# Kernel tuning notes

Hardware: AMD Instinct MI355X
Metric: run time of the kernel (lower is better)

The kernel has to match this reference:

```python
"""Hybrid decoder block: parallel token mixers with sigmoid-gated merge (Griffin-style).

Per layer:
  h      = RMSNorm(x)
  proj   = h @ W_in    (one combined projection; columns split among all head groups and gates)
  A      = dilated sliding-window softmax attention, 3 head groups with (window, dilation)
           (128,1), (512,4), (2048,16); QK-norm, NoPE; group outputs merged per head slot
           weighted by their softmax denominators (LongNet mixture)
  B      = gated linear attention (GLA), chunked, low-rank forget gates, head norm + swish output gate
  mix    = sigmoid(g_A) * (A @ W_A) + sigmoid(g_B) * (B @ W_B)
  x      = x + mix @ W_out
  x      = x + relu(RMSNorm(x) @ W_up)^2 @ W_down
Inputs: x (BATCH, SEQ, D_MODEL) float32 plus per-layer parameters stacked on a leading DEPTH axis.
Output: (BATCH, SEQ, D_MODEL).
"""
import jax, jax.numpy as jnp
from jax import lax
import numpy as np

D_MODEL = 1024
BATCH = 2
SEQ = 8192
DEPTH = 1

ATTN_GROUPS = ((128, 1), (512, 4), (2048, 16))
ATTN_HEADS_PER_GROUP = 8
ATTN_HEAD_DIM = 64
ATTN_BLOCK = 128
N_ATTN_HEADS = len(ATTN_GROUPS) * ATTN_HEADS_PER_GROUP
ATTN_QKV_WIDTH = 3 * N_ATTN_HEADS * ATTN_HEAD_DIM
ATTN_OUT = ATTN_HEADS_PER_GROUP * ATTN_HEAD_DIM

GLA_HEADS = 4
GLA_DK = D_MODEL // 2
GLA_DV = D_MODEL
GLA_HK = GLA_DK // GLA_HEADS
GLA_HV = GLA_DV // GLA_HEADS
GLA_GATE_RANK = 16
GLA_TAU = 16.0
GLA_CHUNK = 64

D_FF = 4 * D_MODEL

N_BRANCHES = 2
EPS = 1e-6

_IN_SIZES = (ATTN_QKV_WIDTH, GLA_DK, GLA_DK, GLA_DV, GLA_DV, GLA_GATE_RANK, N_BRANCHES * D_MODEL)
D_IN = sum(_IN_SIZES)
_IN_OFFSETS = tuple(int(v) for v in np.cumsum(_IN_SIZES)[:-1])


def rms_norm(x, g):
    xf = x.astype(jnp.float32)
    y = xf * lax.rsqrt(jnp.mean(jnp.square(xf), axis=-1, keepdims=True) + EPS)
    return (y * g.astype(jnp.float32)).astype(x.dtype)


def _dilated_group(q, k, v, window, dilation):
    """Causal dilated sliding-window attention for one head group.
    q,k,v: [B, S, H, E]. Query t attends to keys t - j*dilation, j = 0..window//dilation.
    Keys are gathered by stride: positions with equal residue mod dilation form a subsequence,
    on which the pattern is a banded causal window of window//dilation + 1 keys.
    Returns output [B, S, H, E] (float32) and log softmax denominator [B, S, H]."""
    b, s, h, e = q.shape
    n_back = window // dilation
    blk = ATTN_BLOCK
    assert n_back <= blk
    seg = dilation * blk
    s_pad = -(-s // seg) * seg
    L = s_pad // dilation
    nb = L // blk

    def to_blocks(t):
        t = jnp.pad(t, ((0, 0), (0, s_pad - s), (0, 0), (0, 0)))
        t = t.reshape(b, L, dilation, h, e).transpose(0, 2, 3, 1, 4)
        return t.reshape(b, dilation, h, nb, blk, e)

    def with_prev(t):
        prev = jnp.pad(t[:, :, :, :-1], ((0, 0), (0, 0), (0, 0), (1, 0), (0, 0), (0, 0)))
        return jnp.concatenate([prev, t], axis=4)

    qb, kb, vb = to_blocks(q), to_blocks(k), to_blocks(v)
    kw, vw = with_prev(kb), with_prev(vb)
    scores = jnp.einsum('bdhnqe,bdhnke->bdhnqk', qb, kw).astype(jnp.float32) * (e ** -0.5)
    qi = jnp.arange(blk)[:, None]
    ki = jnp.arange(2 * blk)[None, :]
    dist = blk + qi - ki
    first = (jnp.arange(nb) == 0)[:, None, None]
    valid = (dist >= 0) & (dist <= n_back) & ~(first & (ki < blk))
    scores = jnp.where(valid, scores, -jnp.inf)
    mx = jnp.max(scores, axis=-1, keepdims=True)
    p = jnp.exp(scores - mx)
    den = jnp.sum(p, axis=-1, keepdims=True)
    o = jnp.einsum('bdhnqk,bdhnke->bdhnqe', p, vw.astype(jnp.float32)) / den
    lse = (mx + jnp.log(den))[..., 0]
    o = o.reshape(b, dilation, h, L, e).transpose(0, 3, 1, 2, 4).reshape(b, s_pad, h, e)[:, :s]
    lse = lse.reshape(b, dilation, h, L).transpose(0, 3, 1, 2).reshape(b, s_pad, h)[:, :s]
    return o, lse


def dilated_attention(q, k, v, gq, gk):
    """q,k,v: [B, S, N_ATTN_HEADS, E]; head groups are contiguous blocks of ATTN_HEADS_PER_GROUP heads.
    Head slot i of every group is merged: sum_g w_g * o_g with w_g = s_g / sum_g' s_g' (s = softmax
    denominator). Returns [B, S, ATTN_OUT]."""
    b, s = q.shape[:2]
    q = rms_norm(q, gq)
    k = rms_norm(k, gk)
    outs, lses = [], []
    for gi, (window, dilation) in enumerate(ATTN_GROUPS):
        sl = slice(gi * ATTN_HEADS_PER_GROUP, (gi + 1) * ATTN_HEADS_PER_GROUP)
        o, l = _dilated_group(q[:, :, sl], k[:, :, sl], v[:, :, sl], window, dilation)
        outs.append(o)
        lses.append(l)
    wts = jax.nn.softmax(jnp.stack(lses, axis=0), axis=0)
    o = jnp.sum(wts[..., None] * jnp.stack(outs, axis=0), axis=0)
    return o.reshape(b, s, ATTN_OUT).astype(v.dtype)


def gated_linear_attention(q, k, v, log_a):
    """GLA recurrence S_t = diag(a_t) S_{t-1} + k_t^T v_t, o_t = q_t S_t, in chunked form.
    q,k,log_a: [B, S, H, HK]; v: [B, S, H, HV]. Returns [B, S, H, HV]."""
    b, s, h, dk = q.shape
    dv = v.shape[-1]
    c = GLA_CHUNK
    n = s // c

    def chunks(t):
        return t.reshape(b, n, c, h, t.shape[-1]).transpose(1, 0, 3, 2, 4).astype(jnp.float32)

    qc = chunks(q) * (dk ** -0.5)
    kc, vc, ac = chunks(k), chunks(v), chunks(log_a)
    causal = jnp.tril(jnp.ones((c, c), dtype=bool))[:, :, None]

    def step(state, inp):
        qt, kt, vt, at = inp
        bcum = jnp.cumsum(at, axis=2)
        o_inter = jnp.einsum('bhtk,bhkv->bhtv', qt * jnp.exp(bcum), state)
        diff = bcum[:, :, :, None, :] - bcum[:, :, None, :, :]
        decay = jnp.exp(jnp.where(causal, diff, -jnp.inf))
        attn = jnp.einsum('bhtk,bhsk,bhtsk->bhts', qt, kt, decay)
        o_intra = jnp.einsum('bhts,bhsv->bhtv', attn, vt)
        blast = bcum[:, :, -1:, :]
        state = (jnp.exp(blast[:, :, 0, :])[..., None] * state
                 + jnp.einsum('bhsk,bhsv->bhkv', kt * jnp.exp(blast - bcum), vt))
        return state, o_inter + o_intra

    state0 = jnp.zeros((b, h, dk, dv), jnp.float32)
    _, o = lax.scan(step, state0, (qc, kc, vc, ac))
    return o.transpose(1, 0, 3, 2, 4).reshape(b, s, h, dv).astype(v.dtype)


def setup_inputs(seed: int = 0) -> dict:
    key = jax.random.key(seed)
    ks = jax.random.split(key, 16)
    f32 = jnp.float32

    def dense(k, fan_in, fan_out):
        return jax.random.normal(k, (DEPTH, fan_in, fan_out), f32) * fan_in ** -0.5

    def gain(k, n):
        return 1.0 + 0.02 * jax.random.normal(k, (DEPTH, n), f32)

    return {
        'x': jax.random.normal(ks[0], (BATCH, SEQ, D_MODEL), f32),
        'norm1_g': gain(ks[1], D_MODEL),
        'w_in': dense(ks[2], D_MODEL, D_IN),
        'attn_q_norm_g': gain(ks[3], ATTN_HEAD_DIM),
        'attn_k_norm_g': gain(ks[4], ATTN_HEAD_DIM),
        'gla_gate_up': dense(ks[5], GLA_GATE_RANK, GLA_DK),
        'gla_gate_bias': 0.1 * jax.random.normal(ks[6], (DEPTH, GLA_DK), f32),
        'gla_out_norm_g': gain(ks[7], GLA_HV),
        'branch_gate_bias': 0.1 * jax.random.normal(ks[8], (DEPTH, N_BRANCHES * D_MODEL), f32),
        'w_attn_branch': dense(ks[9], ATTN_OUT, D_MODEL),
        'w_gla_branch': dense(ks[10], GLA_DV, D_MODEL),
        'w_out': dense(ks[11], D_MODEL, D_MODEL),
        'norm2_g': gain(ks[12], D_MODEL),
        'w_ff_up': dense(ks[13], D_MODEL, D_FF),
        'w_ff_down': dense(ks[14], D_FF, D_MODEL),
    }


def reference(x, norm1_g, w_in, attn_q_norm_g, attn_k_norm_g, gla_gate_up, gla_gate_bias,
              gla_out_norm_g, branch_gate_bias, w_attn_branch, w_gla_branch, w_out,
              norm2_g, w_ff_up, w_ff_down):
    b, s, _ = x.shape
    for l in range(DEPTH):
        h = rms_norm(x, norm1_g[l])
        proj = jnp.einsum('bsd,de->bse', h, w_in[l])
        p_attn, p_q, p_k, p_v, p_r, p_a, p_gate = jnp.split(proj, _IN_OFFSETS, axis=-1)

        qkv = p_attn.reshape(b, s, 3, N_ATTN_HEADS, ATTN_HEAD_DIM)
        o_attn = dilated_attention(qkv[:, :, 0], qkv[:, :, 1], qkv[:, :, 2],
                                   attn_q_norm_g[l], attn_k_norm_g[l])

        gate_logits = (p_a @ gla_gate_up[l] + gla_gate_bias[l]).astype(jnp.float32)
        log_a = jax.nn.log_sigmoid(gate_logits) / GLA_TAU
        o_gla = gated_linear_attention(
            p_q.reshape(b, s, GLA_HEADS, GLA_HK),
            p_k.reshape(b, s, GLA_HEADS, GLA_HK),
            p_v.reshape(b, s, GLA_HEADS, GLA_HV),
            log_a.reshape(b, s, GLA_HEADS, GLA_HK))
        o_gla = rms_norm(o_gla, gla_out_norm_g[l]).reshape(b, s, GLA_DV) * jax.nn.silu(p_r)

        gates = jax.nn.sigmoid(p_gate + branch_gate_bias[l]).reshape(b, s, N_BRANCHES, D_MODEL)
        mixed = (gates[:, :, 0] * (o_attn @ w_attn_branch[l])
                 + gates[:, :, 1] * (o_gla @ w_gla_branch[l]))
        x = x + mixed @ w_out[l]

        h2 = rms_norm(x, norm2_g[l])
        x = x + jnp.square(jax.nn.relu(h2 @ w_ff_up[l])) @ w_ff_down[l]
    return x
```

## Files before the change

### kernel.hip

```cpp
#include <hip/hip_runtime.h>
#include <hip/hip_cooperative_groups.h>
#include <cstdio>
#include <cstdint>
#include <cmath>
namespace cg = cooperative_groups;
namespace pg8 {
#define PG8_LAS __attribute__((address_space(3)))
typedef unsigned short bf16_t;
typedef short bf16x8 __attribute__((ext_vector_type(8)));
typedef float f32x4 __attribute__((ext_vector_type(4)));
typedef unsigned u32x4 __attribute__((ext_vector_type(4)));
constexpr int BM = 256, BK = 64, HALF = 128, HTB = HALF * BK * 2  , STAGE_BYTES = 8 * HTB, NXCD = 8, WGM = 8;

__host__ __device__ __forceinline__ int lds_byte(int r, int c) { const int st = (r >> 4) * 2 + (c >> 5), rr = r & 15, cc = c & 31, ob = rr * 64 + cc * 2; return st * 1024 + (ob ^ (((ob >> 9) & 1) << 5)); }
__host__ __device__ __forceinline__ void stage_rc(int b, int& R, int& C) { const int st = b / 1024, sb = b % 1024, swz = sb ^ (((sb >> 9) & 1) << 5); R = (st >> 1) * 16 + swz / 64; C = (st & 1) * 32 + (swz % 64) / 2; }
__host__ __device__ __forceinline__ int perm32(int rho) { const int n = rho >> 4, i = rho & 15; return 8 * (i >> 2) + 4 * n + (i & 3); }

struct Unit { int pm, pn; };
struct Gemm { const bf16_t* A; const bf16_t* Bt; int M, N, K; };

struct StaticOrder {
    int nM, nN, nwg, G, c;
    __host__ __device__ void init(int M, int N, int G_, int c_) { nM = M / BM; nN = N / BM; nwg = nM * nN; G = G_; c = c_; }
    __host__ __device__ bool next(int i, Unit& u) const {
        const long L = (long)i * G + c; if (L >= nwg) return false;
        int wgid = (int)L; { const int q = nwg / NXCD, r = nwg % NXCD, xcd = wgid % NXCD, off = wgid / NXCD; wgid = (xcd < r ? xcd * (q + 1) : r * (q + 1) + (xcd - r) * q) + off; }
        const int nig = WGM * nN, gid = wgid / nig, fm = gid * WGM, gsz = (nM - fm) < WGM ? (nM - fm) : WGM;
        u.pm = fm + ((wgid % nig) % gsz); u.pn = (wgid % nig) / gsz; return true;
    }
    __device__ __forceinline__ void a_ready(const Unit&) const {}
    __device__ __forceinline__ void done(const Unit&) const {}
};
typedef float f32x2 __attribute__((ext_vector_type(2)));
typedef __bf16 bf16x2_cv __attribute__((ext_vector_type(2)));
__device__ __forceinline__ unsigned cvt_pk_bf16(float lo, float hi) { const f32x2 v = {lo, hi}; const bf16x2_cv b = __builtin_convertvector(v, bf16x2_cv); return __builtin_bit_cast(unsigned, b); }
__device__ __forceinline__ float bflo(unsigned w) { return __uint_as_float(w << 16); }
__device__ __forceinline__ float bfhi(unsigned w) { return __uint_as_float(w & 0xffff0000u); }
__device__ __forceinline__ void unpack8(const u32x4 w, float (&f)[8]) { f[0] = bflo(w.x); f[1] = bfhi(w.x); f[2] = bflo(w.y); f[3] = bfhi(w.y); f[4] = bflo(w.z); f[5] = bfhi(w.z); f[6] = bflo(w.w); f[7] = bfhi(w.w); }
__device__ __forceinline__ u32x4 pack8(const float (&v)[8]) { u32x4 w; w.x = cvt_pk_bf16(v[0], v[1]); w.y = cvt_pk_bf16(v[2], v[3]); w.z = cvt_pk_bf16(v[4], v[5]); w.w = cvt_pk_bf16(v[6], v[7]); return w; }
__device__ __forceinline__ float fsigmoid(float x) { return 1.0f / (1.0f + __expf(-x)); }

struct EpiProj {
    static constexpr bool PERM = true, AFTER_DRAIN = false;
    bf16_t* proj; bf16_t* vt; bf16_t* gates; const float* r1; const float* gbias;
    __device__ __forceinline__ void operator()(const f32x4 (&acc)[2][2][4][2], const Unit& u, int wr, int wc, int fr_in, int fq_in) const {
        int fr = fr_in, fq = fq_in; asm volatile("" : "+v"(fr), "+v"(fq));
        const int ct = u.pn; const int row0 = u.pm * BM + wr * 64 + fr; const int cl = wc * 32 + 8 * fq;
#pragma unroll
        for (int ai = 0; ai < 2; ++ai)
#pragma unroll
            for (int m = 0; m < 4; ++m) {
                const int row = row0 + ai * HALF + m * 16; const float rs = r1[row];
#pragma unroll
                for (int bj = 0; bj < 2; ++bj) {
                    const f32x4 v0 = acc[ai][bj][m][0] * rs, v1 = acc[ai][bj][m][1] * rs;
                    float v[8] = {v0[0], v0[1], v0[2], v0[3], v1[0], v1[1], v1[2], v1[3]};
                    const int c = cl + bj * HALF;
                    if (ct < 22) { *(u32x4*)(proj + (size_t)row * 6656 + ct * 256 + c) = pack8(v); }
                    else if (ct < 26) { const u32x4 w = pack8(v); bf16_t* p = vt + (size_t)((ct - 22) * 256 + c) * 8192 + row;
                        p[0] = (bf16_t)(w.x & 0xffffu); p[8192] = (bf16_t)(w.x >> 16); p[2 * 8192] = (bf16_t)(w.y & 0xffffu); p[3 * 8192] = (bf16_t)(w.y >> 16);
                        p[4 * 8192] = (bf16_t)(w.z & 0xffffu); p[5 * 8192] = (bf16_t)(w.z >> 16); p[6 * 8192] = (bf16_t)(w.w & 0xffffu); p[7 * 8192] = (bf16_t)(w.w >> 16); }
                    else if (ct < 30) {
#pragma unroll
                        for (int i = 0; i < 8; ++i) v[i] = v[i] * fsigmoid(v[i]);
                        *(u32x4*)(proj + (size_t)row * 6656 + (ct - 4) * 256 + c) = pack8(v); }
                    else { const int gc = (ct - 30) * 256 + c; const f32x4 b0 = *(const f32x4*)(gbias + gc), b1 = *(const f32x4*)(gbias + gc + 4);
                        const float bb[8] = {b0[0], b0[1], b0[2], b0[3], b1[0], b1[1], b1[2], b1[3]};
#pragma unroll
                        for (int i = 0; i < 8; ++i) v[i] = fsigmoid(v[i] + bb[i]);
                        *(u32x4*)(gates + (size_t)row * 2048 + gc) = pack8(v); }
                }
            }
    }
};
struct EpiBranch {
    static constexpr bool PERM = true, AFTER_DRAIN = false;
    bf16_t* mixed; const bf16_t* gates; int goff; int add;
    __device__ __forceinline__ void operator()(const f32x4 (&acc)[2][2][4][2], const Unit& u, int wr, int wc, int fr_in, int fq_in) const {
        int fr = fr_in, fq = fq_in; asm volatile("" : "+v"(fr), "+v"(fq));
        const int row0 = u.pm * BM + wr * 64 + fr; const int cl = u.pn * BM + wc * 32 + 8 * fq;
#pragma unroll
        for (int ai = 0; ai < 2; ++ai)
#pragma unroll
            for (int m = 0; m < 4; ++m) {
                const int row = row0 + ai * HALF + m * 16;
#pragma unroll
                for (int bj = 0; bj < 2; ++bj) {
                    const int c = cl + bj * HALF; float g[8], v[8];
                    unpack8(*(const u32x4*)(gates + (size_t)row * 2048 + goff + c), g);
                    const f32x4 v0 = acc[ai][bj][m][0], v1 = acc[ai][bj][m][1];
                    v[0] = v0[0] * g[0]; v[1] = v0[1] * g[1]; v[2] = v0[2] * g[2]; v[3] = v0[3] * g[3]; v[4] = v1[0] * g[4]; v[5] = v1[1] * g[5]; v[6] = v1[2] * g[6]; v[7] = v1[3] * g[7];
                    if (add) { float t[8]; unpack8(*(const u32x4*)(mixed + (size_t)row * 1024 + c), t);
#pragma unroll
                        for (int i = 0; i < 8; ++i) v[i] += t[i]; }
                    *(u32x4*)(mixed + (size_t)row * 1024 + c) = pack8(v);
                }
            }
    }
};
struct EpiOut1 {
    static constexpr bool PERM = true, AFTER_DRAIN = false;
    const float* x; float* out; bf16_t* x1b; float* ss2;
    __device__ __forceinline__ void operator()(const f32x4 (&acc)[2][2][4][2], const Unit& u, int wr, int wc, int fr_in, int fq_in) const {
        int fr = fr_in, fq = fq_in; asm volatile("" : "+v"(fr), "+v"(fq));
        const int row0 = u.pm * BM + wr * 64 + fr; const int cl = u.pn * BM + wc * 32 + 8 * fq;
#pragma unroll
        for (int ai = 0; ai < 2; ++ai)
#pragma unroll
            for (int m = 0; m < 4; ++m) {
                const int row = row0 + ai * HALF + m * 16; float ssq = 0.f;
#pragma unroll
                for (int bj = 0; bj < 2; ++bj) {
                    const size_t off = (size_t)row * 1024 + cl + bj * HALF;
                    const f32x4 o0 = *(const f32x4*)(x + off) + acc[ai][bj][m][0], o1 = *(const f32x4*)(x + off + 4) + acc[ai][bj][m][1];
                    *(f32x4*)(out + off) = o0; *(f32x4*)(out + off + 4) = o1;
                    const float v[8] = {o0[0], o0[1], o0[2], o0[3], o1[0], o1[1], o1[2], o1[3]};
                    *(u32x4*)(x1b + off) = pack8(v);
#pragma unroll
                    for (int i = 0; i < 8; ++i) ssq += v[i] * v[i];
                }
                ssq += __shfl_xor(ssq, 16); ssq += __shfl_xor(ssq, 32);
                if (fq == 0) ss2[(size_t)row * 16 + u.pn * 4 + wc] = ssq;
            }
    }
};
struct EpiUp {
    static constexpr bool PERM = true, AFTER_DRAIN = false;
    bf16_t* U; const float* ss2;
    __device__ __forceinline__ void operator()(const f32x4 (&acc)[2][2][4][2], const Unit& u, int wr, int wc, int fr_in, int fq_in) const {
        int fr = fr_in, fq = fq_in; asm volatile("" : "+v"(fr), "+v"(fq));
        const int row0 = u.pm * BM + wr * 64 + fr; const int cl = u.pn * BM + wc * 32 + 8 * fq;
#pragma unroll
        for (int ai = 0; ai < 2; ++ai)
#pragma unroll
            for (int m = 0; m < 4; ++m) {
                const int row = row0 + ai * HALF + m * 16;
                const f32x4* sp = (const f32x4*)(ss2 + (size_t)row * 16); const f32x4 s0 = sp[0], s1 = sp[1], s2 = sp[2], s3 = sp[3];
                const float s = ((s0[0] + s0[1]) + (s0[2] + s0[3])) + ((s1[0] + s1[1]) + (s1[2] + s1[3])) + ((s2[0] + s2[1]) + (s2[2] + s2[3])) + ((s3[0] + s3[1]) + (s3[2] + s3[3]));
                const float rs = 1.0f / sqrtf(s * (1.0f / 1024.0f) + 1e-6f);
#pragma unroll
                for (int bj = 0; bj < 2; ++bj) {
                    const f32x4 v0 = acc[ai][bj][m][0] * rs, v1 = acc[ai][bj][m][1] * rs;
                    float v[8] = {v0[0], v0[1], v0[2], v0[3], v1[0], v1[1], v1[2], v1[3]};
#pragma unroll
                    for (int i = 0; i < 8; ++i) { const float r = fmaxf(v[i], 0.f); v[i] = r * r; }
                    *(u32x4*)(U + (size_t)row * 4096 + cl + bj * HALF) = pack8(v);
                }
            }
    }
};
struct EpiDown {
    static constexpr bool PERM = true, AFTER_DRAIN = false;
    float* out;
    __device__ __forceinline__ void operator()(const f32x4 (&acc)[2][2][4][2], const Unit& u, int wr, int wc, int fr_in, int fq_in) const {
        int fr = fr_in, fq = fq_in; asm volatile("" : "+v"(fr), "+v"(fq));
        const int row0 = u.pm * BM + wr * 64 + fr; const int cl = u.pn * BM + wc * 32 + 8 * fq;
#pragma unroll
        for (int ai = 0; ai < 2; ++ai)
#pragma unroll
            for (int m = 0; m < 4; ++m) {
                const int row = row0 + ai * HALF + m * 16;
#pragma unroll
                for (int bj = 0; bj < 2; ++bj) {
                    const size_t off = (size_t)row * 1024 + cl + bj * HALF;
                    const f32x4 o0 = *(const f32x4*)(out + off) + acc[ai][bj][m][0], o1 = *(const f32x4*)(out + off + 4) + acc[ai][bj][m][1];
                    *(f32x4*)(out + off) = o0; *(f32x4*)(out + off + 4) = o1;
                }
            }
    }
};
template <class Epi, class Sched, bool ALIGN_EPI = false, bool SP2 = false>
__device__ __forceinline__ void gemm_phase(PG8_LAS unsigned char* lds, const Gemm g, const Sched& S, const Epi& E) {
    int tid_l = threadIdx.x; asm volatile("" : "+v"(tid_l));
    const int tid = tid_l, wid = __builtin_amdgcn_readfirstlane(tid >> 6), lane = tid & 63, wr = wid >> 2, wc = wid & 3, fr = lane & 15, fq = lane >> 4;
    const int K = g.K, nt = K / BK;
    unsigned voffA[2], voffB[2];
#pragma unroll
    for (int i = 0; i < 2; ++i) { int R, C; stage_rc(tid * 16 + i * 8192, R, C); const int Rb = Epi::PERM ? ((R & ~31) + perm32(R & 31)) : R;
        voffA[i] = (unsigned)(R * K + C) * 2u; voffB[i] = (unsigned)(Rb * K + C) * 2u; }
    const size_t kstep = (size_t)(BK * 2);
    const size_t hstep = (size_t)HALF * K * 2;
    const size_t tstep = 2 * hstep;
    const unsigned ldsw = (unsigned)wid * 1024u;
    const int aoff = lds_byte(wr * 64 + fr, fq * 8), boff = lds_byte(wc * 32 + fr, fq * 8);
#define PG8_SA(b, h) (((b) * 2 + (h)) * HTB)
#define PG8_SB(b, h) ((4 + (b) * 2 + (h)) * HTB)
#define PG8_STAGE(bufoff, gbase, voff) do { _Pragma("unroll") for (int _i = 0; _i < 2; ++_i) \
        __builtin_amdgcn_global_load_lds((const unsigned*)((const char*)(gbase) + (voff)[_i]), (PG8_LAS unsigned*)(lds + (bufoff) + ldsw + _i * 8192), 16, 0, 0); } while (0)
#define PG8_LDA(dst, b, h) do { _Pragma("unroll") for (int m = 0; m < 4; ++m) _Pragma("unroll") for (int k = 0; k < 2; ++k) dst[m][k] = *(const PG8_LAS bf16x8*)(lds + PG8_SA(b, h) + aoff + m * 2048 + k * 1024); } while (0)
#define PG8_LDB(dst, b, h) do { _Pragma("unroll") for (int n = 0; n < 2; ++n) _Pragma("unroll") for (int k = 0; k < 2; ++k) dst[n][k] = *(const PG8_LAS bf16x8*)(lds + PG8_SB(b, h) + boff + n * 2048 + k * 1024); } while (0)
#define PG8_MMA(ai, bj, At, Bt) do { __builtin_amdgcn_s_setprio(1); _Pragma("unroll") for (int m = 0; m < 4; ++m) _Pragma("unroll") for (int n = 0; n < 2; ++n) _Pragma("unroll") for (int k = 0; k < 2; ++k) \
        acc[ai][bj][m][n] = __builtin_amdgcn_mfma_f32_16x16x32_bf16(Bt[n][k], At[m][k], acc[ai][bj][m][n], 0, 0, 0); __builtin_amdgcn_s_setprio(0); } while (0)
#define PG8_WAIT_V(n) asm volatile("s_waitcnt vmcnt(" #n ")" ::: "memory")
#define PG8_WAIT_L(n) asm volatile("s_waitcnt lgkmcnt(" #n ")" ::: "memory")
#define PG8_BAR __builtin_amdgcn_s_barrier()
#define PG8_SCHED __builtin_amdgcn_sched_barrier(0)
    Unit cur, nxt; int ui = 0;
    if (!S.next(0, cur)) return;
    f32x4 acc[2][2][4][2];
#pragma unroll
    for (int a = 0; a < 2; ++a)
#pragma unroll
        for (int b = 0; b < 2; ++b)
#pragma unroll
            for (int m = 0; m < 4; ++m)
#pragma unroll
                for (int n = 0; n < 2; ++n) acc[a][b][m][n] = (f32x4){0.f, 0.f, 0.f, 0.f};
    bf16x8 At[4][2], B0[2][2], B1[2][2];
    const char* cA = (const char*)g.A + (size_t)cur.pm * tstep; const char* cB = (const char*)g.Bt + (size_t)cur.pn * tstep;
    S.a_ready(cur);
    if constexpr (SP2) {
        PG8_STAGE(PG8_SB(0, 0), cB, voffB); PG8_STAGE(PG8_SB(0, 1), cB + hstep, voffB); PG8_STAGE(PG8_SA(0, 0), cA, voffA); PG8_STAGE(PG8_SA(0, 1), cA + hstep, voffA);
        if (wr == 1) PG8_BAR;
        PG8_WAIT_V(2); PG8_BAR;
        PG8_STAGE(PG8_SB(1, 0), cB + kstep, voffB); PG8_STAGE(PG8_SA(1, 0), cA + kstep, voffA); PG8_STAGE(PG8_SB(1, 1), cB + hstep + kstep, voffB);
        PG8_WAIT_V(6); PG8_BAR;
    } else {
        PG8_STAGE(PG8_SB(0, 0), cB, voffB); PG8_STAGE(PG8_SA(0, 0), cA, voffA); PG8_STAGE(PG8_SB(0, 1), cB + hstep, voffB); PG8_STAGE(PG8_SA(0, 1), cA + hstep, voffA);
        if (wr == 1) PG8_BAR;
        PG8_WAIT_V(4); PG8_BAR;
        PG8_STAGE(PG8_SB(1, 0), cB + kstep, voffB); PG8_STAGE(PG8_SA(1, 0), cA + kstep, voffA); PG8_STAGE(PG8_SB(1, 1), cB + hstep + kstep, voffB);
        PG8_WAIT_V(6); PG8_BAR;
    }
    for (;;) {
        const bool has_next = S.next(ui + 1, nxt);
        const char* nA = has_next ? (const char*)g.A + (size_t)nxt.pm * tstep : cA; const char* nB = has_next ? (const char*)g.Bt + (size_t)nxt.pn * tstep : cB;
        for (int t = 0; t < nt; t += 2) {
            const bool last = (t == nt - 2);
            const char* a1 = cA + (size_t)(t + 1) * kstep;
            const char* a2 = last ? nA : cA + (size_t)(t + 2) * kstep; const char* b2 = last ? nB : cB + (size_t)(t + 2) * kstep;
            const char* a3 = a2 + kstep; const char* b3 = b2 + kstep;
            if (last && has_next) S.a_ready(nxt);
            if constexpr (SP2) {
            PG8_LDB(B0, 0, 0); PG8_LDB(B1, 0, 1); PG8_SCHED; PG8_LDA(At, 0, 0); PG8_STAGE(PG8_SA(1, 1), a1 + hstep, voffA);
            PG8_WAIT_V(8); PG8_WAIT_L(0); PG8_BAR; PG8_MMA(0, 0, At, B0); PG8_MMA(0, 1, At, B1); PG8_BAR; PG8_SCHED;
            PG8_LDA(At, 0, 1); PG8_STAGE(PG8_SB(0, 0), b2, voffB); PG8_STAGE(PG8_SB(0, 1), b2 + hstep, voffB); PG8_STAGE(PG8_SA(0, 0), a2, voffA);
            PG8_WAIT_V(8); PG8_WAIT_L(0); PG8_BAR; PG8_MMA(1, 0, At, B0); PG8_MMA(1, 1, At, B1); PG8_BAR; PG8_SCHED;
            PG8_LDB(B0, 1, 0); PG8_LDB(B1, 1, 1); PG8_SCHED; PG8_LDA(At, 1, 0); PG8_STAGE(PG8_SA(0, 1), a2 + hstep, voffA);
            PG8_WAIT_V(8); PG8_WAIT_L(0); PG8_BAR; PG8_MMA(0, 0, At, B0); PG8_MMA(0, 1, At, B1); PG8_BAR; PG8_SCHED;
            PG8_LDA(At, 1, 1); PG8_STAGE(PG8_SB(1, 0), b3, voffB); PG8_STAGE(PG8_SB(1, 1), b3 + hstep, voffB); PG8_STAGE(PG8_SA(1, 0), a3, voffA);
            PG8_WAIT_V(8); PG8_WAIT_L(0); PG8_BAR; PG8_MMA(1, 0, At, B0); PG8_MMA(1, 1, At, B1); PG8_BAR; PG8_SCHED;
            } else {
            PG8_LDB(B0, 0, 0); PG8_SCHED; PG8_LDA(At, 0, 0); PG8_STAGE(PG8_SA(1, 1), a1 + hstep, voffA);
            PG8_WAIT_L(8); PG8_BAR; PG8_WAIT_L(0); PG8_MMA(0, 0, At, B0); PG8_BAR; PG8_SCHED;
            PG8_LDB(B1, 0, 1); PG8_STAGE(PG8_SB(0, 0), b2, voffB);
            PG8_BAR; PG8_WAIT_L(0); PG8_MMA(0, 1, At, B1); PG8_BAR;
            PG8_LDA(At, 0, 1); PG8_STAGE(PG8_SA(0, 0), a2, voffA);
            PG8_BAR; PG8_WAIT_L(0); PG8_MMA(1, 0, At, B0); PG8_BAR; PG8_SCHED;
            PG8_STAGE(PG8_SB(0, 1), b2 + hstep, voffB);
            PG8_WAIT_V(6); PG8_BAR; PG8_MMA(1, 1, At, B1); PG8_BAR;
            PG8_LDB(B0, 1, 0); PG8_SCHED; PG8_LDA(At, 1, 0); PG8_STAGE(PG8_SA(0, 1), a2 + hstep, voffA);
            PG8_WAIT_L(8); PG8_BAR; PG8_WAIT_L(0); PG8_MMA(0, 0, At, B0); PG8_BAR; PG8_SCHED;
            PG8_LDB(B1, 1, 1); PG8_STAGE(PG8_SB(1, 0), b3, voffB);
            PG8_BAR; PG8_WAIT_L(0); PG8_MMA(0, 1, At, B1); PG8_BAR;
            PG8_LDA(At, 1, 1); PG8_STAGE(PG8_SA(1, 0), a3, voffA);
            PG8_BAR; PG8_WAIT_L(0); PG8_MMA(1, 0, At, B0); PG8_BAR; PG8_SCHED;
            PG8_STAGE(PG8_SB(1, 1), b3 + hstep, voffB);
            PG8_WAIT_V(6); PG8_BAR; PG8_MMA(1, 1, At, B1); PG8_BAR;
            }
        }
        if constexpr (ALIGN_EPI) { if (wr == 0) PG8_BAR; }
        if constexpr (!Epi::AFTER_DRAIN) { E(acc, cur, wr, wc, fr, fq); S.done(cur); }
        if (!has_next) break;
#pragma unroll
        for (int a = 0; a < 2; ++a)
#pragma unroll
            for (int b = 0; b < 2; ++b)
#pragma unroll
                for (int m = 0; m < 4; ++m)
#pragma unroll
                    for (int n = 0; n < 2; ++n) acc[a][b][m][n] = (f32x4){0.f, 0.f, 0.f, 0.f};
        cur = nxt; cA = nA; cB = nB; ++ui;
        if constexpr (ALIGN_EPI) { if (wr == 1) PG8_BAR; }
    }
    PG8_WAIT_V(0);
    if constexpr (!ALIGN_EPI) { if (wr == 0) PG8_BAR; }
    PG8_BAR;
    if constexpr (Epi::AFTER_DRAIN) { E.fused(acc, cur, wr, wc, fr, fq, lds, wid, lane); S.done(cur); }
#undef PG8_SA
#undef PG8_SB
#undef PG8_STAGE
#undef PG8_LDA
#undef PG8_LDB
#undef PG8_MMA
#undef PG8_WAIT_V
#undef PG8_WAIT_L
#undef PG8_BAR
#undef PG8_SCHED
}
}
#define LAS __attribute__((address_space(3)))
#define GAS __attribute__((address_space(1)))
typedef unsigned short bf16;
typedef unsigned v4u __attribute__((ext_vector_type(4)));
typedef float f32x4 __attribute__((ext_vector_type(4)));
constexpr int NWAVES = 8, NTHREADS = 512;
constexpr int SEQ = 8192, DM = 1024, MTOK = 16384, DIN = 9744, N1 = 9728, PLD = 6656, FF = 4096;
constexpr float EPS = 1e-6f;
constexpr size_t MiB = 1u << 20;
constexpr size_t WS_WIN = 1 * MiB, WS_WA = 20 * MiB, WS_WB = 21 * MiB, WS_WO = 23 * MiB, WS_WUP = 25 * MiB, WS_WDN = 33 * MiB;
constexpr size_t WS_XB = 41 * MiB, WS_PROJ = 73 * MiB, WS_VT = 177 * MiB, WS_A1 = 193 * MiB, WS_A2 = 209 * MiB;
constexpr size_t WS_R1 = 241 * MiB, WS_PA = 242 * MiB, WS_SS2 = 243 * MiB, WS_MISC = 244 * MiB;
constexpr size_t WS_MIXED = 73 * MiB, WS_U = 73 * MiB, WS_END = 256 * MiB;
constexpr int LDS_BYTES = 155648, LDS_BARST = 155584;
constexpr size_t WS_BAR = 0;

__device__ __forceinline__ float bf2f(bf16 h) { return __uint_as_float(((unsigned)h) << 16); }
__device__ __forceinline__ unsigned f2bf(float f) { unsigned u = __builtin_bit_cast(unsigned, f); return (u + 0x7fffu + ((u >> 16) & 1u)) >> 16; }
__device__ __forceinline__ unsigned pk2(float lo, float hi) { return f2bf(lo) | (f2bf(hi) << 16); }
__device__ __forceinline__ float wave_sum(float v) {
#pragma unroll
    for (int o = 1; o < 64; o <<= 1) v += __shfl_xor(v, o);
    return v;
}
__device__ __forceinline__ float log_sigmoid(float x) { return fminf(x, 0.f) - log1pf(__expf(-fabsf(x))); }

#ifndef REPMASK
#define REPMASK 0
#endif
struct Args { const float* in[15]; float* out; unsigned char* ws; int ph_lo, ph_hi, rep, pad; };

__device__ __forceinline__ void p0_transpose_item(const float* W, int ldw, int srccol0, const float* kscale, int kmask, float cscale,
                                                  bf16* WT, int K, int dstrow0, int k0, LAS float* scr, int lane) {
    float v[32];
    const GAS float* wp = (const GAS float*)W + (size_t)(k0 + (lane >> 5)) * ldw + srccol0 + (lane & 31);
#pragma unroll
    for (int i = 0; i < 32; ++i) v[i] = wp[(size_t)(2 * i) * ldw];
    const int c = lane & 7;
    f32x4 s0 = (f32x4){cscale, cscale, cscale, cscale}, s1 = s0;
    if (kscale) { const int kb = (k0 + 8 * c) & kmask; s0 = *(const GAS f32x4*)((const GAS float*)kscale + kb) * cscale; s1 = *(const GAS f32x4*)((const GAS float*)kscale + kb + 4) * cscale; }
#pragma unroll
    for (int i = 0; i < 32; ++i) scr[(2 * i + (lane >> 5)) * 33 + (lane & 31)] = v[i];
    asm volatile("s_waitcnt lgkmcnt(0)" ::: "memory");
#pragma unroll
    for (int j = 0; j < 4; ++j) { const int n = (lane >> 3) + 8 * j; const LAS float* s = scr + (8 * c) * 33 + n;
        v4u o; o.x = pk2(s[0 * 33] * s0[0], s[1 * 33] * s0[1]); o.y = pk2(s[2 * 33] * s0[2], s[3 * 33] * s0[3]); o.z = pk2(s[4 * 33] * s1[0], s[5 * 33] * s1[1]); o.w = pk2(s[6 * 33] * s1[2], s[7 * 33] * s1[3]);
        *(GAS v4u*)((GAS bf16*)WT + (size_t)(dstrow0 + n) * K + k0 + 8 * c) = o; }
    asm volatile("s_waitcnt lgkmcnt(0)" ::: "memory");
}

#define XB_TMO      128
#define XB_XCNT(j)  (256  + 64 * (j))
#define XB_XSUB(j)  (1280 + 64 * (j))
#define XB_XGEN(j)  (2304 + 64 * (j))
#define XB_TOP      3328
#define XB_TOPGEN   3392
#define XCD_BAR_WORDS 3456
#define XB_SPIN_CAP (1u << 18)

__device__ __forceinline__ unsigned xb_ld(unsigned* p)              { return __hip_atomic_load(p, __ATOMIC_RELAXED, __HIP_MEMORY_SCOPE_AGENT); }
__device__ __forceinline__ unsigned xb_add(unsigned* p, unsigned v) { return __hip_atomic_fetch_add(p, v, __ATOMIC_RELAXED, __HIP_MEMORY_SCOPE_AGENT); }
__device__ __forceinline__ unsigned xb_xcc_id() { return (unsigned)__builtin_amdgcn_s_getreg((3 << 11) | 20) & 0xFu; }
#define XB_SPIN(cond, bar) do { unsigned _sp = 0; while (cond) { __builtin_amdgcn_s_sleep(1); \
    if ((++_sp & 255u) == 0u) { if (xb_ld(&(bar)[XB_TMO])) break; if (_sp > XB_SPIN_CAP) { atomicAdd(&(bar)[XB_TMO], 1u); break; } } } } while (0)

struct XcdBarrier {
    unsigned* bar; unsigned x;
    volatile LAS unsigned* st;
};

__device__ __forceinline__ XcdBarrier xcd_barrier_post(unsigned* bar, volatile LAS unsigned* st) {
    XcdBarrier b; b.bar = bar; b.x = xb_xcc_id(); b.st = st;
    if (threadIdx.x == 0) (void)xb_add(&bar[XB_XCNT(b.x)], 1u);
    return b;
}
__device__ __forceinline__ void xcd_barrier_complete(unsigned* bar, unsigned x, unsigned& nloc, unsigned& nx) {
    const unsigned G = gridDim.x * gridDim.y * gridDim.z;
    unsigned sum, cnt, mine, sp = 0u;
    for (;;) {
        sum = 0u; cnt = 0u; mine = 0u;
#pragma unroll
        for (unsigned j = 0; j < 16; ++j) { const unsigned c = xb_ld(&bar[XB_XCNT(j)]); sum += c; cnt += (c > 0u) ? 1u : 0u; mine = (j == x) ? c : mine; }
        if (sum == G) break;
        __builtin_amdgcn_s_sleep(1);
        if ((++sp & 255u) == 0u) { if (xb_ld(&bar[XB_TMO])) break; if (sp > XB_SPIN_CAP) { atomicAdd(&bar[XB_TMO], 1u); break; } }
    }
    nloc = mine > 0u ? mine : 1u; nx = cnt > 0u ? cnt : 1u;
}

__device__ __forceinline__ void xcd_barrier(const XcdBarrier& b) {
    asm volatile("s_waitcnt vmcnt(0)" ::: "memory");
    __syncthreads();
    if (threadIdx.x == 0) {
        unsigned* bar = b.bar;
        __builtin_amdgcn_s_waitcnt(0);
        unsigned nloc = b.st[0], nx = b.st[1];
        if (nloc == 0u) { xcd_barrier_complete(bar, b.x, nloc, nx); b.st[0] = nloc; b.st[1] = nx; }
        const unsigned old = xb_add(&bar[XB_XSUB(b.x)], 1u);
        const unsigned gen = old / nloc;
        if (old + 1u == (gen + 1u) * nloc) {
            __builtin_amdgcn_fence(__ATOMIC_RELEASE, "agent");
            asm volatile("s_waitcnt vmcnt(0)" ::: "memory");
            const unsigned og = xb_add(&bar[XB_TOP], 1u);
            const unsigned tg = og / nx;
            if (og + 1u == (tg + 1u) * nx) xb_add(&bar[XB_TOPGEN], 1u);
            else XB_SPIN(xb_ld(&bar[XB_TOPGEN]) == tg, bar);
            __builtin_amdgcn_fence(__ATOMIC_ACQUIRE, "agent");
            xb_add(&bar[XB_XGEN(b.x)], 1u);
            asm volatile("s_waitcnt vmcnt(0)" ::: "memory");
        } else {
            XB_SPIN(xb_ld(&bar[XB_XGEN(b.x)]) == gen, bar);
            __builtin_amdgcn_fence(__ATOMIC_ACQUIRE, "agent");
            asm volatile("s_waitcnt vmcnt(0)" ::: "memory");
        }
    }
    __syncthreads();
}

typedef short bf16x8_t __attribute__((ext_vector_type(8)));
typedef short s16x4_t __attribute__((ext_vector_type(4)));
constexpr int AT_PITCH = 144;
constexpr int AT_KL = 0, AT_VL = 256 * AT_PITCH;
constexpr int N_ATT_ITEMS = 1536;
struct AttnRegs { v4u k[4], v[4], q[2]; };
__device__ __forceinline__ void attn_decode(int it, int& g, int& slot, int& d, int& r, int& n) {
    g = it >> 9; const int rem = it & 511; slot = rem & 7; const int rest = rem >> 3; const int sh = 2 * g; d = 1 << sh; r = rest >> (6 - sh); n = rest & ((64 >> sh) - 1);
}
__device__ __forceinline__ void attn_prefetch(AttnRegs& R, const bf16* PROJ_, int it, int tid, int wave, int lane) {
    int g, slot, d, r, n; attn_decode(it, g, slot, d, r, n); const int hd = g * 8 + slot; const int c = tid & 7;
#pragma unroll
    for (int p = 0; p < 4; ++p) { const int row = p * 64 + (tid >> 3); const int sp = (n - 1) * 128 + row;
        if (n > 0 || p >= 2) { const GAS bf16* base = (const GAS bf16*)PROJ_ + (size_t)(sp * d + r) * PLD + hd * 64 + c * 8; R.k[p] = *(const GAS v4u*)(base + 1536); R.v[p] = *(const GAS v4u*)(base + 3072); }
        else { R.k[p] = (v4u){0u, 0u, 0u, 0u}; R.v[p] = (v4u){0u, 0u, 0u, 0u}; } }
    const int fr = lane & 15, fq = lane >> 4; const GAS bf16* qb = (const GAS bf16*)PROJ_ + (size_t)((n * 128 + 16 * wave + fr) * d + r) * PLD + hd * 64 + 8 * fq;
    R.q[0] = *(const GAS v4u*)(qb); R.q[1] = *(const GAS v4u*)(qb + 32);
}
__device__ __forceinline__ void attn_stage(const AttnRegs& R, LAS unsigned char* lds, const float (&gkr)[8], int tid) {
    const int c = tid & 7;
#pragma unroll
    for (int p = 0; p < 4; ++p) { const int row = p * 64 + (tid >> 3); float f[8]; pg8::unpack8(R.k[p], f); float ss = 0.f;
#pragma unroll
        for (int i = 0; i < 8; ++i) ss += f[i] * f[i];
        ss += __shfl_xor(ss, 1); ss += __shfl_xor(ss, 2); ss += __shfl_xor(ss, 4);
        const float rs = 1.0f / sqrtf(ss * (1.0f / 64.0f) + EPS);
#pragma unroll
        for (int i = 0; i < 8; ++i) f[i] = f[i] * rs * gkr[i];
        *(LAS v4u*)(lds + AT_KL + row * AT_PITCH + c * 16) = pg8::pack8(f);
        *(LAS v4u*)(lds + AT_VL + row * AT_PITCH + c * 16) = R.v[p]; }
}
__device__ __forceinline__ void attn_compute(const AttnRegs& R, LAS unsigned char* lds, bf16* PROJ_, float* ML_, const float (&gqr)[16], int it, int wave, int lane, bool do_store) {
    int g, slot, d, r, n; attn_decode(it, g, slot, d, r, n); const int hd = g * 8 + slot;
    const int fr = lane & 15, fq = lane >> 4, w = wave;
    float qf[16]; { float t0[8], t1[8]; pg8::unpack8(R.q[0], t0); pg8::unpack8(R.q[1], t1);
#pragma unroll
        for (int i = 0; i < 8; ++i) { qf[i] = t0[i]; qf[8 + i] = t1[i]; } }
    float ss = 0.f;
#pragma unroll
    for (int i = 0; i < 16; ++i) ss += qf[i] * qf[i];
    ss += __shfl_xor(ss, 16); ss += __shfl_xor(ss, 32);
    const float qs = (1.0f / sqrtf(ss * (1.0f / 64.0f) + EPS)) * (0.125f * 1.4426950408889634f);
    bf16x8_t qa[2];
    { float t0[8], t1[8];
#pragma unroll
      for (int i = 0; i < 8; ++i) { t0[i] = qf[i] * qs * gqr[i]; t1[i] = qf[8 + i] * qs * gqr[8 + i]; }
      qa[0] = __builtin_bit_cast(bf16x8_t, pg8::pack8(t0)); qa[1] = __builtin_bit_cast(bf16x8_t, pg8::pack8(t1)); }
    f32x4 sc[9];
#pragma unroll
    for (int kti = 0; kti < 9; ++kti) { f32x4 acc = (f32x4){0.f, 0.f, 0.f, 0.f}; const LAS unsigned char* kp = lds + AT_KL + ((w + kti) * 16 + fr) * AT_PITCH + fq * 16;
#pragma unroll
        for (int ks = 0; ks < 2; ++ks) { const bf16x8_t kf = *(const LAS bf16x8_t*)(kp + ks * 64); acc = __builtin_amdgcn_mfma_f32_16x16x32_bf16(kf, qa[ks], acc, 0, 0, 0); }
        sc[kti] = acc; if (kti % 3 == 2) __builtin_amdgcn_sched_barrier(0); }
    float mx = -INFINITY;
#pragma unroll
    for (int j = 0; j < 4; ++j) { if (4 * fq + j < fr) sc[0][j] = -INFINITY; if (4 * fq + j > fr) sc[8][j] = -INFINITY; }
#pragma unroll
    for (int kti = 0; kti < 9; ++kti) { if (n == 0 && w + kti < 8) sc[kti] = (f32x4){-INFINITY, -INFINITY, -INFINITY, -INFINITY};
#pragma unroll
        for (int j = 0; j < 4; ++j) mx = fmaxf(mx, sc[kti][j]); }
    mx = fmaxf(mx, __shfl_xor(mx, 16)); mx = fmaxf(mx, __shfl_xor(mx, 32));
    float den = 0.f;
#pragma unroll
    for (int kti = 0; kti < 9; ++kti)
#pragma unroll
        for (int j = 0; j < 4; ++j) { const float pv = __builtin_amdgcn_exp2f(sc[kti][j] - mx); sc[kti][j] = pv; den += pv; }
    den += __shfl_xor(den, 16); den += __shfl_xor(den, 32);
    __builtin_amdgcn_sched_barrier(0);
    f32x4 o[4];
#pragma unroll
    for (int et = 0; et < 4; ++et) o[et] = (f32x4){0.f, 0.f, 0.f, 0.f};
    const int q_ = (lane >> 2) & 3, p_ = lane & 3;
#pragma unroll
    for (int kk = 0; kk < 5; ++kk) { const int kt0 = w + 2 * kk, kt1 = (kk < 4) ? kt0 + 1 : kt0;
        v4u aw; aw.x = pg8::cvt_pk_bf16(sc[2 * kk][0], sc[2 * kk][1]); aw.y = pg8::cvt_pk_bf16(sc[2 * kk][2], sc[2 * kk][3]);
        if (kk < 4) { aw.z = pg8::cvt_pk_bf16(sc[(kk < 4) ? 2 * kk + 1 : 0][0], sc[(kk < 4) ? 2 * kk + 1 : 0][1]); aw.w = pg8::cvt_pk_bf16(sc[(kk < 4) ? 2 * kk + 1 : 0][2], sc[(kk < 4) ? 2 * kk + 1 : 0][3]); } else { aw.z = 0u; aw.w = 0u; }
        const bf16x8_t af = __builtin_bit_cast(bf16x8_t, aw);
        const LAS unsigned char* v0 = lds + AT_VL + (kt0 * 16 + 4 * fq + q_) * AT_PITCH + p_ * 8; const LAS unsigned char* v1 = lds + AT_VL + (kt1 * 16 + 4 * fq + q_) * AT_PITCH + p_ * 8;
#pragma unroll
        for (int et = 0; et < 4; ++et) {
            const s16x4_t lo = __builtin_bit_cast(s16x4_t, __builtin_amdgcn_ds_read_tr16_b64_v4i16((LAS s16x4_t*)(v0 + et * 32)));
            const s16x4_t hi = __builtin_bit_cast(s16x4_t, __builtin_amdgcn_ds_read_tr16_b64_v4i16((LAS s16x4_t*)(v1 + et * 32)));
            const bf16x8_t bfr = (bf16x8_t){lo[0], lo[1], lo[2], lo[3], hi[0], hi[1], hi[2], hi[3]};
            o[et] = __builtin_amdgcn_mfma_f32_16x16x32_bf16(af, bfr, o[et], 0, 0, 0); }
        __builtin_amdgcn_sched_barrier(0); }
    if (do_store)
#pragma unroll
    for (int j = 0; j < 4; ++j) { GAS bf16* op = (GAS bf16*)PROJ_ + (size_t)((n * 128 + 16 * w + 4 * fq + j) * d + r) * PLD + hd * 64 + fr;
#pragma unroll
        for (int et = 0; et < 4; ++et) op[et * 16] = (bf16)f2bf(o[et][j]); }
    if (fq == 0) { GAS float* mp = (GAS float*)ML_ + (size_t)((n * 128 + 16 * w + fr) * d + r) * 48 + (g * 8 + slot) * 2; mp[0] = mx; mp[1] = den; }
}


constexpr int GL_QG = 0, GL_KG = 17408, GL_KDT = 34816, GL_VTL = 53248, GL_PL = 90112, GL_EB = 99328, GL_PAL = 99840, GL_GT = 103936, GL_SSQ = 105984, GL_RS = 108032, GL_QR = 108544, GL_KR = 124928, GL_UP = 141312;
typedef unsigned u32x2_t __attribute__((ext_vector_type(2)));
struct GlaLd { v4u vt[4], q[2], k[2]; float pa[2]; };
template <bool FULL>
__device__ __forceinline__ void gla_load(GlaLd& L, int b, int h, int tok0, const bf16* PROJ_, const bf16* VT_, const float* PA_, int tid) {
    const GAS float* pap = (const GAS float*)PA_ + (size_t)(b * SEQ + tok0) * 16; L.pa[0] = pap[tid]; L.pa[1] = pap[tid + 512];
#pragma unroll
    for (int i = 0; i < 4; ++i) { const int piece = tid + 512 * i, v = piece >> 3, cc = piece & 7; L.vt[i] = *(const GAS v4u*)((const GAS bf16*)VT_ + (size_t)(h * 256 + v) * SEQ + tok0 + cc * 8); }
#pragma unroll
    for (int i = 0; i < 2; ++i) { const int piece = tid + 512 * i, row = piece >> 4, c16 = piece & 15; const GAS bf16* rp = (const GAS bf16*)PROJ_ + (size_t)(tok0 + row) * PLD + h * 128 + c16 * 8;
        L.k[i] = *(const GAS v4u*)(rp + 5120); if (FULL) L.q[i] = *(const GAS v4u*)(rp + 4608); }
}
template <bool FULL>
__device__ __forceinline__ void gla_stage(const GlaLd& L, LAS unsigned char* lds, int tid) {
    LAS float* PAL = (LAS float*)(lds + GL_PAL); PAL[tid] = L.pa[0]; PAL[tid + 512] = L.pa[1];
#pragma unroll
    for (int i = 0; i < 4; ++i) { const int piece = tid + 512 * i, v = piece >> 3, cc = piece & 7; *(LAS v4u*)(lds + GL_VTL + v * 144 + cc * 16) = L.vt[i]; }
#pragma unroll
    for (int i = 0; i < 2; ++i) { const int piece = tid + 512 * i; *(LAS v4u*)(lds + GL_KR + piece * 16) = L.k[i]; if (FULL) *(LAS v4u*)(lds + GL_QR + piece * 16) = L.q[i]; }
}
__device__ __forceinline__ float log_sigmoid_fast(float x) { return fminf(x, 0.f) - __logf(1.0f + __expf(-fabsf(x))); }
template <bool FULL>
__device__ __forceinline__ void gla_item(LAS unsigned char* lds, int b, int item, const bf16* PROJ_, const bf16* VT_, const float* PA_, const float* gate_up_, const float* gate_bias_,
                                         float* SBUF_, float* DBUF_, bf16* A2_, int tid_in, int wave, int lane_in) {
    int tid = tid_in, lane = lane_in; asm volatile("" : "+v"(tid), "+v"(lane));
    const int h = item >> 5, seg = item & 31;
    const int kd = tid & 127, tq = tid >> 7, fr = lane & 15, fq = lane >> 4, w = wave;
    GlaLd L; gla_load<FULL>(L, b, h, seg * 256, PROJ_, VT_, PA_, tid);
    { LAS float* UP = (LAS float*)(lds + GL_UP);
#pragma unroll
      for (int i = 0; i < 4; ++i) { const int idx = tid + 512 * i, r = idx >> 7, k2 = idx & 127; UP[k2 * 20 + r] = gate_up_[r * 512 + h * 128 + k2]; } }
    const float bk = gate_bias_[h * 128 + kd];
    f32x4 S[8][2];
#pragma unroll
    for (int mtk = 0; mtk < 8; ++mtk)
#pragma unroll
        for (int nt = 0; nt < 2; ++nt)
#pragma unroll
            for (int j = 0; j < 4; ++j) S[mtk][nt][j] = FULL ? ((const GAS float*)SBUF_)[((size_t)item * 64 + (mtk * 2 + nt) * 4 + j) * 512 + tid] : 0.f;
    float segsum = 0.f;
    const int tid_item = tid, lane_item = lane;
    for (int c = 0; c < 4; ++c) {
        const int tok0 = seg * 256 + c * 64;
        int tid = tid_item, lane = lane_item; asm volatile("" : "+v"(tid), "+v"(lane));
        const int kd = tid & 127, tq = tid >> 7, fr = lane & 15, fq = lane >> 4;
        gla_stage<FULL>(L, lds, tid);
        __syncthreads();
        if (!FULL && c < 3) gla_load<FULL>(L, b, h, tok0 + 64, PROJ_, VT_, PA_, tid);
        float cb[16];
        { const LAS f32x4* pl = (const LAS f32x4*)(lds + GL_PAL); float run = 0.f; float upr[16];
          { const LAS f32x4* up4 = (const LAS f32x4*)(lds + GL_UP + kd * 80);
#pragma unroll
            for (int q4 = 0; q4 < 4; ++q4) { const f32x4 u = up4[q4]; upr[4 * q4] = u[0]; upr[4 * q4 + 1] = u[1]; upr[4 * q4 + 2] = u[2]; upr[4 * q4 + 3] = u[3]; } }
#pragma unroll
          for (int i = 0; i < 16; ++i) { const int t = 16 * tq + i; float lg = bk;
#pragma unroll
              for (int q4 = 0; q4 < 4; ++q4) { const f32x4 pv = pl[t * 4 + q4]; lg += pv[0] * upr[4 * q4] + pv[1] * upr[4 * q4 + 1] + pv[2] * upr[4 * q4 + 2] + pv[3] * upr[4 * q4 + 3]; }
              run += log_sigmoid_fast(lg) * (1.0f / 16.0f); cb[i] = run; } }
        { LAS float* GT = (LAS float*)(lds + GL_GT); GT[tq * 128 + kd] = cb[15]; }
        __syncthreads();
        float off = 0.f, tot = 0.f;
        { const LAS float* GT = (const LAS float*)(lds + GL_GT);
#pragma unroll
          for (int q = 0; q < 4; ++q) { const float gv = GT[q * 128 + kd]; tot += gv; off += (q < tq) ? gv : 0.f; } }
        { float kdv[16];
#pragma unroll
          for (int i = 0; i < 16; ++i) { const int t = 16 * tq + i; const float bc = cb[i] + off; const float kf = bf2f(*(const LAS unsigned short*)(lds + GL_KR + t * 256 + kd * 2)); kdv[i] = kf * __expf(tot - bc);
              if (FULL) { const float qf = bf2f(*(const LAS unsigned short*)(lds + GL_QR + t * 256 + kd * 2));
                  *(LAS unsigned short*)(lds + GL_QG + t * 272 + kd * 2) = (unsigned short)f2bf(qf * __expf(bc));
                  *(LAS unsigned short*)(lds + GL_KG + t * 272 + kd * 2) = (unsigned short)f2bf(kf * __expf(-bc)); } }
          float lo8[8], hi8[8];
#pragma unroll
          for (int i = 0; i < 8; ++i) { lo8[i] = kdv[i]; hi8[i] = kdv[8 + i]; }
          *(LAS v4u*)(lds + GL_KDT + kd * 144 + tq * 32) = pg8::pack8(lo8); *(LAS v4u*)(lds + GL_KDT + kd * 144 + tq * 32 + 16) = pg8::pack8(hi8); }
        if (tq == 0) ((LAS float*)(lds + GL_EB))[kd] = __expf(tot);
        segsum += tot;
        __syncthreads();
        if (FULL) {
            const int mt = w >> 1;
#pragma unroll
            for (int sti = 0; sti < 2; ++sti) { const int st = 2 * (w & 1) + sti; f32x4 acc = (f32x4){0.f, 0.f, 0.f, 0.f};
                if (st <= mt) {
#pragma unroll
                    for (int ks = 0; ks < 4; ++ks) { const bf16x8_t kf = *(const LAS bf16x8_t*)(lds + GL_KG + (16 * st + fr) * 272 + (32 * ks + 8 * fq) * 2);
                        const bf16x8_t qf = *(const LAS bf16x8_t*)(lds + GL_QG + (16 * mt + fr) * 272 + (32 * ks + 8 * fq) * 2);
                        acc = __builtin_amdgcn_mfma_f32_16x16x32_bf16(kf, qf, acc, 0, 0, 0); }
                    if (st == mt) {
#pragma unroll
                        for (int j = 0; j < 4; ++j) if (4 * fq + j > fr) acc[j] = 0.f; } }
                u32x2_t wv; wv.x = pg8::cvt_pk_bf16(acc[0], acc[1]); wv.y = pg8::cvt_pk_bf16(acc[2], acc[3]);
                *(LAS u32x2_t*)(lds + GL_PL + (16 * mt + fr) * 144 + (16 * st + 4 * fq) * 2) = wv; }
            __syncthreads();
        }
        bf16x8_t vf[2][2];
#pragma unroll
        for (int ks2 = 0; ks2 < 2; ++ks2)
#pragma unroll
            for (int nt = 0; nt < 2; ++nt) vf[ks2][nt] = *(const LAS bf16x8_t*)(lds + GL_VTL + (32 * w + 16 * nt + fr) * 144 + (32 * ks2 + 8 * fq) * 2);
        f32x4 o[4][2];
        if (FULL) {
#pragma unroll
            for (int mt = 0; mt < 4; ++mt) { o[mt][0] = (f32x4){0.f, 0.f, 0.f, 0.f}; o[mt][1] = (f32x4){0.f, 0.f, 0.f, 0.f}; }
#pragma unroll
            for (int ks = 0; ks < 4; ++ks) { bf16x8_t bfr[2];
#pragma unroll
                for (int nt = 0; nt < 2; ++nt) { v4u wv; wv.x = pg8::cvt_pk_bf16(S[2 * ks][nt][0], S[2 * ks][nt][1]); wv.y = pg8::cvt_pk_bf16(S[2 * ks][nt][2], S[2 * ks][nt][3]);
                    wv.z = pg8::cvt_pk_bf16(S[2 * ks + 1][nt][0], S[2 * ks + 1][nt][1]); wv.w = pg8::cvt_pk_bf16(S[2 * ks + 1][nt][2], S[2 * ks + 1][nt][3]); bfr[nt] = __builtin_bit_cast(bf16x8_t, wv); }
#pragma unroll
                for (int mt = 0; mt < 4; ++mt) { const u32x2_t a0 = *(const LAS u32x2_t*)(lds + GL_QG + (16 * mt + fr) * 272 + (32 * ks + 4 * fq) * 2), a1 = *(const LAS u32x2_t*)(lds + GL_QG + (16 * mt + fr) * 272 + (32 * ks + 16 + 4 * fq) * 2);
                    const v4u aw = (v4u){a0.x, a0.y, a1.x, a1.y}; const bf16x8_t af = __builtin_bit_cast(bf16x8_t, aw);
                    o[mt][0] = __builtin_amdgcn_mfma_f32_16x16x32_bf16(af, bfr[0], o[mt][0], 0, 0, 0); o[mt][1] = __builtin_amdgcn_mfma_f32_16x16x32_bf16(af, bfr[1], o[mt][1], 0, 0, 0); } }
#pragma unroll
            for (int ks2 = 0; ks2 < 2; ++ks2)
#pragma unroll
                for (int mt = 0; mt < 4; ++mt) { const bf16x8_t pf = *(const LAS bf16x8_t*)(lds + GL_PL + (16 * mt + fr) * 144 + (32 * ks2 + 8 * fq) * 2);
                    o[mt][0] = __builtin_amdgcn_mfma_f32_16x16x32_bf16(pf, vf[ks2][0], o[mt][0], 0, 0, 0); o[mt][1] = __builtin_amdgcn_mfma_f32_16x16x32_bf16(pf, vf[ks2][1], o[mt][1], 0, 0, 0); }
        }
#pragma unroll
        for (int mtk = 0; mtk < 8; ++mtk) { const f32x4 eb = *(const LAS f32x4*)(lds + GL_EB + (16 * mtk + 4 * fq) * 4);
            S[mtk][0] = S[mtk][0] * eb; S[mtk][1] = S[mtk][1] * eb;
#pragma unroll
            for (int ks2 = 0; ks2 < 2; ++ks2) { const bf16x8_t kf = *(const LAS bf16x8_t*)(lds + GL_KDT + (16 * mtk + fr) * 144 + (32 * ks2 + 8 * fq) * 2);
                S[mtk][0] = __builtin_amdgcn_mfma_f32_16x16x32_bf16(kf, vf[ks2][0], S[mtk][0], 0, 0, 0); S[mtk][1] = __builtin_amdgcn_mfma_f32_16x16x32_bf16(kf, vf[ks2][1], S[mtk][1], 0, 0, 0); } }
        if (FULL) {
            if (c < 3) gla_load<FULL>(L, b, h, tok0 + 64, PROJ_, VT_, PA_, tid);
#pragma unroll
            for (int mt = 0; mt < 4; ++mt)
#pragma unroll
                for (int j = 0; j < 4; ++j) { float sq = o[mt][0][j] * o[mt][0][j] + o[mt][1][j] * o[mt][1][j];
                    sq += __shfl_xor(sq, 1); sq += __shfl_xor(sq, 2); sq += __shfl_xor(sq, 4); sq += __shfl_xor(sq, 8);
                    if (fr == 0) ((LAS float*)(lds + GL_SSQ))[w * 64 + 16 * mt + 4 * fq + j] = sq; }
            __syncthreads();
            if (tid < 64) { const LAS float* sp = (const LAS float*)(lds + GL_SSQ); float tsum = 0.f;
#pragma unroll
                for (int q = 0; q < 8; ++q) tsum += sp[q * 64 + tid];
                ((LAS float*)(lds + GL_RS))[tid] = 1.0f / sqrtf(tsum * (1.0f / 256.0f) + EPS); }
            __syncthreads();
#pragma unroll
            for (int mt = 0; mt < 4; ++mt) { const f32x4 rs = *(const LAS f32x4*)(lds + GL_RS + (16 * mt + 4 * fq) * 4);
#pragma unroll
                for (int j = 0; j < 4; ++j)
#pragma unroll
                    for (int nt = 0; nt < 2; ++nt) *(LAS unsigned short*)(lds + (16 * mt + 4 * fq + j) * 528 + (32 * w + 16 * nt + fr) * 2) = (unsigned short)f2bf(o[mt][nt][j] * rs[j]); }
            __syncthreads();
            v4u rg[4];
#pragma unroll
            for (int i = 0; i < 4; ++i) { const int piece = tid + 512 * i, t = piece >> 5, c8 = piece & 31; rg[i] = *(const GAS v4u*)((const GAS bf16*)PROJ_ + (size_t)(tok0 + t) * PLD + 5632 + h * 256 + c8 * 8); }
#pragma unroll
            for (int i = 0; i < 4; ++i) { const int piece = tid + 512 * i, t = piece >> 5, c8 = piece & 31; float ov[8], rv[8];
                pg8::unpack8(*(const LAS v4u*)(lds + t * 528 + c8 * 16), ov); pg8::unpack8(rg[i], rv);
#pragma unroll
                for (int e = 0; e < 8; ++e) ov[e] *= rv[e];
                *(GAS v4u*)((GAS bf16*)A2_ + (size_t)(b * SEQ + tok0 + t) * DM + h * 256 + c8 * 8) = pg8::pack8(ov); }
        } else {
            __syncthreads();
        }
    }
    if (!FULL) {
#pragma unroll
        for (int mtk = 0; mtk < 8; ++mtk)
#pragma unroll
            for (int nt = 0; nt < 2; ++nt)
#pragma unroll
                for (int j = 0; j < 4; ++j) ((GAS float*)SBUF_)[((size_t)item * 64 + (mtk * 2 + nt) * 4 + j) * 512 + tid] = S[mtk][nt][j];
        if (tq == 0) ((GAS float*)DBUF_)[item * 128 + kd] = __expf(segsum);
    }
}

__global__ void __launch_bounds__(NTHREADS, 2) fwd_kernel(Args a) {
    extern __shared__ __attribute__((aligned(16))) unsigned char lds_raw[];
    LAS unsigned char* lds = (LAS unsigned char*)lds_raw;
    cg::grid_group grid = cg::this_grid();
    const int tid = threadIdx.x, lane = tid & 63, wave = __builtin_amdgcn_readfirstlane(tid >> 6);
    const int G = gridDim.x, bx = blockIdx.x;
    const int gw = bx * NWAVES + wave, NGW = G * NWAVES;
    unsigned char* ws = a.ws;
    const float* x = a.in[0]; const float* g1 = a.in[1]; const float* w_in = a.in[2]; const float* gq = a.in[3]; const float* gk = a.in[4];
    const float* gate_up = a.in[5]; const float* gate_bias = a.in[6]; const float* gla_g = a.in[7]; const float* bgate_bias = a.in[8];
    const float* w_ab = a.in[9]; const float* w_gb = a.in[10]; const float* w_out = a.in[11]; const float* g2 = a.in[12]; const float* w_up = a.in[13]; const float* w_dn = a.in[14];
    bf16* WIN = (bf16*)(ws + WS_WIN); bf16* WA = (bf16*)(ws + WS_WA); bf16* WB = (bf16*)(ws + WS_WB); bf16* WO = (bf16*)(ws + WS_WO);
    bf16* WUP = (bf16*)(ws + WS_WUP); bf16* WDN = (bf16*)(ws + WS_WDN); bf16* XB = (bf16*)(ws + WS_XB); bf16* PROJ = (bf16*)(ws + WS_PROJ);
    bf16* VT = (bf16*)(ws + WS_VT); bf16* A1 = (bf16*)(ws + WS_A1); bf16* A2 = (bf16*)(ws + WS_A2);
    float* R1 = (float*)(ws + WS_R1); float* PA = (float*)(ws + WS_PA); float* SS2 = (float*)(ws + WS_SS2);
    bf16* MIXED = (bf16*)(ws + WS_MIXED); bf16* UB = (bf16*)(ws + WS_U); bf16* GATES = (bf16*)a.out;
    const int lo = a.ph_lo, hi = a.ph_hi; const int repm = a.rep;
    if (tid < 16) ((LAS unsigned*)(lds + LDS_BARST))[tid] = 0u;
    if (bx == 0 && a.ph_lo == 0) for (int i = tid; i < XCD_BAR_WORDS; i += NTHREADS) ((unsigned*)(ws + WS_BAR))[i] = 0u;
    __syncthreads();
#define NREP(bit) (REPMASK ? (((repm >> (bit)) & 1) + 1) : 1)
#define IN(k) (lo <= (k) && (k) < hi)
#define LAUNDER(p) asm volatile("" : "+s"(p))
#define XBAR_OBJ(bb) XcdBarrier bb; bb.bar = (unsigned*)(ws + WS_BAR); bb.x = xb_xcc_id(); bb.st = (volatile LAS unsigned*)(lds + LDS_BARST)
#define SYNC(k) do { if (IN(k) && IN((k) + 1)) { asm volatile("s_waitcnt vmcnt(0) lgkmcnt(0)" ::: "memory"); \
        if ((k) == 0) { grid.sync(); if (threadIdx.x == 0) (void)xb_add((unsigned*)(ws + WS_BAR) + XB_XCNT(xb_xcc_id()), 1u); } \
        else { XBAR_OBJ(bb_); for (int rs_ = 0; rs_ < NREP(8); ++rs_) xcd_barrier(bb_); } } } while (0)

    if (IN(0)) for (int rep_ = 0; rep_ < NREP(0); ++rep_) {
        LAS float* scr = (LAS float*)(lds + 81920 + wave * 8448);
        constexpr int I_IN = 16 * 304, I_A = 8 * 32, I_B = 16 * 32, I_O = 16 * 32, I_UP = 16 * 128, I_DN = 64 * 32;
        constexpr int NITEMS = I_IN + I_A + I_B + I_O + I_UP + I_DN;
        for (int it = gw; it < NITEMS; it += NGW) {
            int r = it;
            if (r < I_IN) { const int kb = r / 304, nb = r % 304; const int n0 = nb * 32; const int src = n0 < 7680 ? n0 : n0 + 16;
                const float cs = (n0 >= 4608 && n0 < 5120) ? 0.08838834764831845f : 1.0f;
                p0_transpose_item(w_in, DIN, src, g1, 1023, cs, WIN, 1024, n0, kb * 64, scr, lane); continue; } r -= I_IN;
            if (r < I_A) { const int kb = r / 32, nb = r % 32; p0_transpose_item(w_ab, 1024, nb * 32, nullptr, 0, 1.0f, WA, 512, nb * 32, kb * 64, scr, lane); continue; } r -= I_A;
            if (r < I_B) { const int kb = r / 32, nb = r % 32; p0_transpose_item(w_gb, 1024, nb * 32, gla_g, 255, 1.0f, WB, 1024, nb * 32, kb * 64, scr, lane); continue; } r -= I_B;
            if (r < I_O) { const int kb = r / 32, nb = r % 32; p0_transpose_item(w_out, 1024, nb * 32, nullptr, 0, 1.0f, WO, 1024, nb * 32, kb * 64, scr, lane); continue; } r -= I_O;
            if (r < I_UP) { const int kb = r / 128, nb = r % 128; p0_transpose_item(w_up, 4096, nb * 32, g2, 1023, 1.0f, WUP, 1024, nb * 32, kb * 64, scr, lane); continue; } r -= I_UP;
            { const int kb = r / 32, nb = r % 32; p0_transpose_item(w_dn, 1024, nb * 32, nullptr, 0, 1.0f, WDN, 4096, nb * 32, kb * 64, scr, lane); }
        }
        LAS float* WAl = (LAS float*)lds;
        for (int idx = tid; idx < 1024 * 16; idx += NTHREADS) { const int k = idx >> 4, r = idx & 15; const int rho = ((k >> 8) * 4 + (k & 3)) * 64 + ((k >> 2) & 63);
            WAl[rho * 20 + r] = w_in[(size_t)k * DIN + 7680 + r] * g1[k]; }
        __syncthreads();
        f32x4 nv[4];
        if (gw < MTOK) { const GAS f32x4* xr0 = (const GAS f32x4*)(x + (size_t)gw * DM) + lane;
#pragma unroll
            for (int j = 0; j < 4; ++j) nv[j] = xr0[64 * j]; }
        for (int row = gw; row < MTOK; row += NGW) {
            asm volatile("" ::: "memory");
            f32x4 v[4]; float ss = 0.f;
#pragma unroll
            for (int j = 0; j < 4; ++j) { v[j] = nv[j]; ss += (v[j][0] * v[j][0] + v[j][1] * v[j][1]) + (v[j][2] * v[j][2] + v[j][3] * v[j][3]); }
            if (row + NGW < MTOK) { const GAS f32x4* xrn = (const GAS f32x4*)(x + (size_t)(row + NGW) * DM) + lane;
#pragma unroll
                for (int j = 0; j < 4; ++j) nv[j] = xrn[64 * j]; }
            ss = wave_sum(ss); const float r1 = 1.0f / sqrtf(ss * (1.0f / 1024.0f) + EPS);
            float pa[16];
#pragma unroll
            for (int r = 0; r < 16; ++r) pa[r] = 0.f;
#pragma unroll
            for (int j = 0; j < 4; ++j)
#pragma unroll
                for (int c = 0; c < 4; ++c) { const float xv = v[j][c]; const LAS f32x4* wp = (const LAS f32x4*)(WAl + ((j * 4 + c) * 64 + lane) * 20);
#pragma unroll
                    for (int q = 0; q < 4; ++q) { const f32x4 w = wp[q]; pa[4 * q] += xv * w[0]; pa[4 * q + 1] += xv * w[1]; pa[4 * q + 2] += xv * w[2]; pa[4 * q + 3] += xv * w[3]; } }
            float mine = 0.f;
#pragma unroll
            for (int r = 0; r < 16; ++r) { const float s = wave_sum(pa[r]); mine = (lane == r) ? s : mine; }
            if (lane < 16) PA[(size_t)row * 16 + lane] = mine * r1;
            if (lane == 0) R1[row] = r1;
            unsigned long long* o8 = (unsigned long long*)(XB + (size_t)row * DM) + lane;
#pragma unroll
            for (int j = 0; j < 4; ++j) o8[64 * j] = (unsigned long long)pk2(v[j][0], v[j][1]) | ((unsigned long long)pk2(v[j][2], v[j][3]) << 32);
        }
        __syncthreads();
    }
    SYNC(0);

    for (int bq = 0; bq < 2; ++bq) {
        int b = bq; LAUNDER(b);
        const int p1 = 1 + 4 * b;
        if (IN(p1)) for (int rep_ = 0; rep_ < NREP(1); ++rep_) {
            pg8::Gemm g{XB + (size_t)b * SEQ * DM, WIN, SEQ, N1, DM}; pg8::StaticOrder S; S.init(SEQ, N1, G, bx);
            pg8::EpiProj E{PROJ, VT, GATES + (size_t)b * SEQ * 2048, R1 + b * SEQ, bgate_bias};
            pg8::gemm_phase<pg8::EpiProj, pg8::StaticOrder, true, true>(lds, g, S, E);
        }
        SYNC(p1);
        int tid_ = threadIdx.x; asm volatile("" : "+v"(tid_)); const int lane_ = tid_ & 63; const int wave_ = __builtin_amdgcn_readfirstlane(tid_ >> 6); int bx_ = bx; LAUNDER(bx_);
        const float* gate_up_ = gate_up; const float* gate_bias_ = gate_bias; const float* PA_ = PA; const bf16* PROJ_ = PROJ; const bf16* VT_ = VT; bf16* A1_ = A1; bf16* A2_ = A2; const float* gq_ = gq; const float* gk_ = gk;
        float* SBUF_ = (float*)(ws + WS_XB); float* DBUF_ = (float*)(ws + WS_MISC + 2 * MiB); float* ML_ = (float*)(ws + WS_MISC);
        LAUNDER(gate_up_); LAUNDER(gate_bias_); LAUNDER(PA_); LAUNDER(PROJ_); LAUNDER(VT_); LAUNDER(A1_); LAUNDER(A2_); LAUNDER(gq_); LAUNDER(gk_); LAUNDER(SBUF_); LAUNDER(DBUF_); LAUNDER(ML_);
        if (IN(p1 + 1)) {
            if (bx_ < 128) for (int rep_ = 0; rep_ < NREP(2); ++rep_) { gla_item<false>(lds, b, bx_, PROJ_, VT_, PA_, gate_up_, gate_bias_, SBUF_, DBUF_, A2_, tid_, wave_, lane_); }
            {
                float gkr[8], gqr[16];
#pragma unroll
                for (int i = 0; i < 8; ++i) gkr[i] = gk_[(tid_ & 7) * 8 + i];
#pragma unroll
                for (int i = 0; i < 8; ++i) { gqr[i] = gq_[8 * (lane_ >> 4) + i]; gqr[8 + i] = gq_[32 + 8 * (lane_ >> 4) + i]; }
                bf16* PROJW = (bf16*)PROJ_;
                const int first = bx_ < 128 ? bx_ : 640 + (bx_ - 128), cnt = bx_ < 128 ? 5 : 7;
                const int nrep_ = NREP(7);
                for (int rep_ = 0; rep_ < nrep_; ++rep_)
                for (int k = 0; k < cnt; ++k) { const int it = first + 128 * k;
                    AttnRegs R; attn_prefetch(R, PROJ_, it, tid_, wave_, lane_);
                    __syncthreads();
                    attn_stage(R, lds, gkr, tid_);
                    __syncthreads();
                    attn_compute(R, lds, PROJW, ML_, gqr, it, wave_, lane_, rep_ == nrep_ - 1);
                }
            }
        }
        SYNC(p1 + 1);
        if (IN(p1 + 2)) {
            { const int gid = bx_ * NTHREADS + tid_;
              if (gid < 4 * 64 * 512) { const int h = gid >> 15, r = (gid >> 9) & 63, tl = gid & 511; const int kdr = 16 * (r >> 3) + 4 * ((tl & 63) >> 4) + (r & 3);
                float loc[32], dec[32];
#pragma unroll
                for (int sg = 0; sg < 32; ++sg) { loc[sg] = ((const GAS float*)SBUF_)[((size_t)(h * 32 + sg) * 64 + r) * 512 + tl]; dec[sg] = ((const GAS float*)DBUF_)[(h * 32 + sg) * 128 + kdr]; }
                float cur = 0.f;
#pragma unroll
                for (int sg = 0; sg < 32; ++sg) { ((GAS float*)SBUF_)[((size_t)(h * 32 + sg) * 64 + r) * 512 + tl] = cur; cur = dec[sg] * cur + loc[sg]; } } }
            {
                for (int idx = bx_ * NTHREADS + tid_; idx < SEQ * 64; idx += G * NTHREADS) {
                    const int t = idx >> 6, slot = (idx >> 3) & 7, c8 = idx & 7;
                    float m[3], dn[3];
#pragma unroll
                    for (int g = 0; g < 3; ++g) { const GAS float* mp = (const GAS float*)ML_ + (size_t)t * 48 + (g * 8 + slot) * 2; m[g] = mp[0]; dn[g] = mp[1]; }
                    const float M = fmaxf(m[0], fmaxf(m[1], m[2])); float D = 0.f; float acc[8];
#pragma unroll
                    for (int i = 0; i < 8; ++i) acc[i] = 0.f;
#pragma unroll
                    for (int g = 0; g < 3; ++g) { const float wg = __builtin_amdgcn_exp2f(m[g] - M); D += wg * dn[g]; float f[8];
                        pg8::unpack8(*(const GAS v4u*)((const GAS bf16*)PROJ_ + (size_t)t * PLD + (g * 8 + slot) * 64 + c8 * 8), f);
#pragma unroll
                        for (int i = 0; i < 8; ++i) acc[i] += wg * f[i]; }
                    const float inv = 1.0f / D;
#pragma unroll
                    for (int i = 0; i < 8; ++i) acc[i] *= inv;
                    *(GAS v4u*)((GAS bf16*)A1_ + (size_t)(b * SEQ + t) * 512 + slot * 64 + c8 * 8) = pg8::pack8(acc);
                }
            }
        }
        SYNC(p1 + 2);
        if (IN(p1 + 3)) {
            if (bx_ < 128) for (int rep_ = 0; rep_ < NREP(3); ++rep_) { gla_item<true>(lds, b, bx_, PROJ_, VT_, PA_, gate_up_, gate_bias_, SBUF_, DBUF_, A2_, tid_, wave_, lane_); __syncthreads(); }
        }
        SYNC(p1 + 3);
    }
    if (IN(9)) for (int rep_ = 0; rep_ < NREP(4); ++rep_) {
        { pg8::Gemm g{A1, WA, MTOK, DM, 512}; pg8::StaticOrder S; S.init(MTOK, DM, G, bx); pg8::EpiBranch E{MIXED, GATES, 0, 0};
          pg8::gemm_phase<pg8::EpiBranch, pg8::StaticOrder, true, true>(lds, g, S, E); }
        __syncthreads();
        { pg8::Gemm g{A2, WB, MTOK, DM, 1024}; pg8::StaticOrder S; S.init(MTOK, DM, G, bx); pg8::EpiBranch E{MIXED, GATES, 1024, 1};
          pg8::gemm_phase<pg8::EpiBranch, pg8::StaticOrder, true, true>(lds, g, S, E); }
    }
    SYNC(9);
    if (IN(10)) for (int rep_ = 0; rep_ < NREP(5); ++rep_) { pg8::Gemm g{MIXED, WO, MTOK, DM, 1024}; pg8::StaticOrder S; S.init(MTOK, DM, G, bx); pg8::EpiOut1 E{x, a.out, XB, SS2};
        pg8::gemm_phase<pg8::EpiOut1, pg8::StaticOrder, true, true>(lds, g, S, E); }
    SYNC(10);
    if (IN(11)) for (int rep_ = 0; rep_ < NREP(6); ++rep_) { pg8::Gemm g{XB, WUP, MTOK, FF, 1024}; pg8::StaticOrder S; S.init(MTOK, FF, G, bx); pg8::EpiUp E{UB, SS2};
        pg8::gemm_phase<pg8::EpiUp, pg8::StaticOrder, true, true>(lds, g, S, E); }
    SYNC(11);
    if (IN(12)) { pg8::Gemm g{UB, WDN, MTOK, DM, FF}; pg8::StaticOrder S; S.init(MTOK, DM, G, bx); pg8::EpiDown E{a.out};
        pg8::gemm_phase<pg8::EpiDown, pg8::StaticOrder, true, true>(lds, g, S, E); }
#undef IN
#undef SYNC
}

extern "C" void kernel_launch(void* const* d_in, const int* in_sizes, int n_in, void* d_out, int out_size, void* d_ws, size_t ws_size, hipStream_t stream) {
    static int grid = 0;
    if (grid == 0) {
        if (n_in != 15 || out_size != MTOK * DM || ws_size < WS_END) { fprintf(stderr, "kernel_launch: unexpected shapes (n_in %d, out %d, ws %zu)\n", n_in, out_size, ws_size); grid = -1; return; }
        int dev = 0, cus = 0, per_cu = 0;
        hipGetDevice(&dev); hipDeviceGetAttribute(&cus, hipDeviceAttributeMultiprocessorCount, dev);
        if (hipFuncSetAttribute((const void*)fwd_kernel, hipFuncAttributeMaxDynamicSharedMemorySize, LDS_BYTES) != hipSuccess) { fprintf(stderr, "kernel_launch: hipFuncSetAttribute failed\n"); grid = -1; return; }
        if (hipOccupancyMaxActiveBlocksPerMultiprocessor(&per_cu, (const void*)fwd_kernel, NTHREADS, LDS_BYTES) != hipSuccess || per_cu < 1) per_cu = 1;
        (void)hipGetLastError();
        grid = cus * per_cu;
        fprintf(stderr, "kernel_launch: grid %d (cus %d x %d)\n", grid, cus, per_cu);
    }
    if (grid < 0) return;
    Args a{};
    for (int i = 0; i < 15; ++i) a.in[i] = (const float*)d_in[i];
    a.out = (float*)d_out; a.ws = (unsigned char*)d_ws; a.ph_lo = 0; a.ph_hi = 13; a.rep = REPMASK; a.pad = 0;
    void* args[] = {&a};
    hipError_t e = hipLaunchCooperativeKernel((const void*)fwd_kernel, dim3(grid), dim3(NTHREADS), args, LDS_BYTES, stream);
    if (e != hipSuccess) fprintf(stderr, "cooperative launch failed: %s (grid %d)\n", hipGetErrorString(e), grid);
}
```

Before: 1.098 ms.

## Restructure GLA into local pass plus fix-up, pipeline attention loads

The GLA pass is split in two. A local pass computes each segment's intra-chunk outputs and stores pre-scaled decayed queries (QGS). The cross-segment state prefix scan then runs right after it, behind a partial barrier over the GLA blocks. A separate fix-up pass adds the inter-segment contribution, replacing the earlier second full GLA sweep and removing one grid-wide phase. Attention work is moved entirely onto the non-GLA blocks, and its K/Q and V loads are software-pipelined across items. This adds a spin barrier and extra workspace traffic.

```diff
diff --git a/kernel.hip b/kernel.hip
--- a/kernel.hip
+++ b/kernel.hip
@@ -412,20 +412,27 @@
 constexpr int AT_PITCH = 144;
 constexpr int AT_KL = 0, AT_VL = 256 * AT_PITCH;
 constexpr int N_ATT_ITEMS = 1536;
-struct AttnRegs { v4u k[4], v[4], q[2]; };
+struct AttnKQ { v4u k[4], q[2]; };
 __device__ __forceinline__ void attn_decode(int it, int& g, int& slot, int& d, int& r, int& n) {
     g = it >> 9; const int rem = it & 511; slot = rem & 7; const int rest = rem >> 3; const int sh = 2 * g; d = 1 << sh; r = rest >> (6 - sh); n = rest & ((64 >> sh) - 1);
 }
-__device__ __forceinline__ void attn_prefetch(AttnRegs& R, const bf16* PROJ_, int it, int tid, int wave, int lane) {
+__device__ __forceinline__ void attn_load_kq(AttnKQ& R, const bf16* PROJ_, int it, int tid, int wave, int lane) {
     int g, slot, d, r, n; attn_decode(it, g, slot, d, r, n); const int hd = g * 8 + slot; const int c = tid & 7;
 #pragma unroll
     for (int p = 0; p < 4; ++p) { const int row = p * 64 + (tid >> 3); const int sp = (n - 1) * 128 + row;
-        if (n > 0 || p >= 2) { const GAS bf16* base = (const GAS bf16*)PROJ_ + (size_t)(sp * d + r) * PLD + hd * 64 + c * 8; R.k[p] = *(const GAS v4u*)(base + 1536); R.v[p] = *(const GAS v4u*)(base + 3072); }
-        else { R.k[p] = (v4u){0u, 0u, 0u, 0u}; R.v[p] = (v4u){0u, 0u, 0u, 0u}; } }
+        if (n > 0 || p >= 2) R.k[p] = *(const GAS v4u*)((const GAS bf16*)PROJ_ + (size_t)(sp * d + r) * PLD + 1536 + hd * 64 + c * 8);
+        else R.k[p] = (v4u){0u, 0u, 0u, 0u}; }
     const int fr = lane & 15, fq = lane >> 4; const GAS bf16* qb = (const GAS bf16*)PROJ_ + (size_t)((n * 128 + 16 * wave + fr) * d + r) * PLD + hd * 64 + 8 * fq;
     R.q[0] = *(const GAS v4u*)(qb); R.q[1] = *(const GAS v4u*)(qb + 32);
 }
-__device__ __forceinline__ void attn_stage(const AttnRegs& R, LAS unsigned char* lds, const float (&gkr)[8], int tid) {
+__device__ __forceinline__ void attn_load_v(v4u (&V)[4], const bf16* PROJ_, int it, int tid) {
+    int g, slot, d, r, n; attn_decode(it, g, slot, d, r, n); const int hd = g * 8 + slot; const int c = tid & 7;
+#pragma unroll
+    for (int p = 0; p < 4; ++p) { const int row = p * 64 + (tid >> 3); const int sp = (n - 1) * 128 + row;
+        if (n > 0 || p >= 2) V[p] = *(const GAS v4u*)((const GAS bf16*)PROJ_ + (size_t)(sp * d + r) * PLD + 3072 + hd * 64 + c * 8);
+        else V[p] = (v4u){0u, 0u, 0u, 0u}; }
+}
+__device__ __forceinline__ void attn_stage_k(const AttnKQ& R, LAS unsigned char* lds, const float (&gkr)[8], int tid) {
     const int c = tid & 7;
 #pragma unroll
     for (int p = 0; p < 4; ++p) { const int row = p * 64 + (tid >> 3); float f[8]; pg8::unpack8(R.k[p], f); float ss = 0.f;
@@ -435,13 +442,17 @@
         const float rs = 1.0f / sqrtf(ss * (1.0f / 64.0f) + EPS);
 #pragma unroll
         for (int i = 0; i < 8; ++i) f[i] = f[i] * rs * gkr[i];
-        *(LAS v4u*)(lds + AT_KL + row * AT_PITCH + c * 16) = pg8::pack8(f);
-        *(LAS v4u*)(lds + AT_VL + row * AT_PITCH + c * 16) = R.v[p]; }
-}
-__device__ __forceinline__ void attn_compute(const AttnRegs& R, LAS unsigned char* lds, bf16* PROJ_, float* ML_, const float (&gqr)[16], int it, int wave, int lane, bool do_store) {
-    int g, slot, d, r, n; attn_decode(it, g, slot, d, r, n); const int hd = g * 8 + slot;
+        *(LAS v4u*)(lds + AT_KL + row * AT_PITCH + c * 16) = pg8::pack8(f); }
+}
+__device__ __forceinline__ void attn_stage_v(const v4u (&V)[4], LAS unsigned char* lds, int tid) {
+    const int c = tid & 7;
+#pragma unroll
+    for (int p = 0; p < 4; ++p) { const int row = p * 64 + (tid >> 3); *(LAS v4u*)(lds + AT_VL + row * AT_PITCH + c * 16) = V[p]; }
+}
+__device__ __forceinline__ void attn_scores(f32x4 (&sc)[9], float& mx, float& den, v4u q0, v4u q1, LAS unsigned char* lds, const float (&gqr)[16], int it, int wave, int lane) {
+    int g, slot, d, r, n; attn_decode(it, g, slot, d, r, n);
     const int fr = lane & 15, fq = lane >> 4, w = wave;
-    float qf[16]; { float t0[8], t1[8]; pg8::unpack8(R.q[0], t0); pg8::unpack8(R.q[1], t1);
+    float qf[16]; { float t0[8], t1[8]; pg8::unpack8(q0, t0); pg8::unpack8(q1, t1);
 #pragma unroll
         for (int i = 0; i < 8; ++i) { qf[i] = t0[i]; qf[8 + i] = t1[i]; } }
     float ss = 0.f;
@@ -454,13 +465,12 @@
 #pragma unroll
       for (int i = 0; i < 8; ++i) { t0[i] = qf[i] * qs * gqr[i]; t1[i] = qf[8 + i] * qs * gqr[8 + i]; }
       qa[0] = __builtin_bit_cast(bf16x8_t, pg8::pack8(t0)); qa[1] = __builtin_bit_cast(bf16x8_t, pg8::pack8(t1)); }
-    f32x4 sc[9];
 #pragma unroll
     for (int kti = 0; kti < 9; ++kti) { f32x4 acc = (f32x4){0.f, 0.f, 0.f, 0.f}; const LAS unsigned char* kp = lds + AT_KL + ((w + kti) * 16 + fr) * AT_PITCH + fq * 16;
 #pragma unroll
         for (int ks = 0; ks < 2; ++ks) { const bf16x8_t kf = *(const LAS bf16x8_t*)(kp + ks * 64); acc = __builtin_amdgcn_mfma_f32_16x16x32_bf16(kf, qa[ks], acc, 0, 0, 0); }
         sc[kti] = acc; if (kti % 3 == 2) __builtin_amdgcn_sched_barrier(0); }
-    float mx = -INFINITY;
+    mx = -INFINITY;
 #pragma unroll
     for (int j = 0; j < 4; ++j) { if (4 * fq + j < fr) sc[0][j] = -INFINITY; if (4 * fq + j > fr) sc[8][j] = -INFINITY; }
 #pragma unroll
@@ -468,13 +478,17 @@
 #pragma unroll
         for (int j = 0; j < 4; ++j) mx = fmaxf(mx, sc[kti][j]); }
     mx = fmaxf(mx, __shfl_xor(mx, 16)); mx = fmaxf(mx, __shfl_xor(mx, 32));
-    float den = 0.f;
+    den = 0.f;
 #pragma unroll
     for (int kti = 0; kti < 9; ++kti)
 #pragma unroll
         for (int j = 0; j < 4; ++j) { const float pv = __builtin_amdgcn_exp2f(sc[kti][j] - mx); sc[kti][j] = pv; den += pv; }
     den += __shfl_xor(den, 16); den += __shfl_xor(den, 32);
     __builtin_amdgcn_sched_barrier(0);
+}
+__device__ __forceinline__ void attn_pv(const f32x4 (&sc)[9], float mx, float den, LAS unsigned char* lds, bf16* PROJ_, float* ML_, int it, int wave, int lane, bool do_store) {
+    int g, slot, d, r, n; attn_decode(it, g, slot, d, r, n); const int hd = g * 8 + slot;
+    const int fr = lane & 15, fq = lane >> 4, w = wave;
     f32x4 o[4];
 #pragma unroll
     for (int et = 0; et < 4; ++et) o[et] = (f32x4){0.f, 0.f, 0.f, 0.f};
@@ -500,55 +514,48 @@
     if (fq == 0) { GAS float* mp = (GAS float*)ML_ + (size_t)((n * 128 + 16 * w + fr) * d + r) * 48 + (g * 8 + slot) * 2; mp[0] = mx; mp[1] = den; }
 }
 
-
 constexpr int GL_QG = 0, GL_KG = 17408, GL_KDT = 34816, GL_VTL = 53248, GL_PL = 90112, GL_EB = 99328, GL_PAL = 99840, GL_GT = 103936, GL_SSQ = 105984, GL_RS = 108032, GL_QR = 108544, GL_KR = 124928, GL_UP = 141312;
 typedef unsigned u32x2_t __attribute__((ext_vector_type(2)));
 struct GlaLd { v4u vt[4], q[2], k[2]; float pa[2]; };
-template <bool FULL>
 __device__ __forceinline__ void gla_load(GlaLd& L, int b, int h, int tok0, const bf16* PROJ_, const bf16* VT_, const float* PA_, int tid) {
     const GAS float* pap = (const GAS float*)PA_ + (size_t)(b * SEQ + tok0) * 16; L.pa[0] = pap[tid]; L.pa[1] = pap[tid + 512];
 #pragma unroll
     for (int i = 0; i < 4; ++i) { const int piece = tid + 512 * i, v = piece >> 3, cc = piece & 7; L.vt[i] = *(const GAS v4u*)((const GAS bf16*)VT_ + (size_t)(h * 256 + v) * SEQ + tok0 + cc * 8); }
 #pragma unroll
     for (int i = 0; i < 2; ++i) { const int piece = tid + 512 * i, row = piece >> 4, c16 = piece & 15; const GAS bf16* rp = (const GAS bf16*)PROJ_ + (size_t)(tok0 + row) * PLD + h * 128 + c16 * 8;
-        L.k[i] = *(const GAS v4u*)(rp + 5120); if (FULL) L.q[i] = *(const GAS v4u*)(rp + 4608); }
-}
-template <bool FULL>
+        L.k[i] = *(const GAS v4u*)(rp + 5120); L.q[i] = *(const GAS v4u*)(rp + 4608); }
+}
 __device__ __forceinline__ void gla_stage(const GlaLd& L, LAS unsigned char* lds, int tid) {
     LAS float* PAL = (LAS float*)(lds + GL_PAL); PAL[tid] = L.pa[0]; PAL[tid + 512] = L.pa[1];
 #pragma unroll
     for (int i = 0; i < 4; ++i) { const int piece = tid + 512 * i, v = piece >> 3, cc = piece & 7; *(LAS v4u*)(lds + GL_VTL + v * 144 + cc * 16) = L.vt[i]; }
 #pragma unroll
-    for (int i = 0; i < 2; ++i) { const int piece = tid + 512 * i; *(LAS v4u*)(lds + GL_KR + piece * 16) = L.k[i]; if (FULL) *(LAS v4u*)(lds + GL_QR + piece * 16) = L.q[i]; }
+    for (int i = 0; i < 2; ++i) { const int piece = tid + 512 * i; *(LAS v4u*)(lds + GL_KR + piece * 16) = L.k[i]; *(LAS v4u*)(lds + GL_QR + piece * 16) = L.q[i]; }
 }
 __device__ __forceinline__ float log_sigmoid_fast(float x) { return fminf(x, 0.f) - __logf(1.0f + __expf(-fabsf(x))); }
-template <bool FULL>
-__device__ __forceinline__ void gla_item(LAS unsigned char* lds, int b, int item, const bf16* PROJ_, const bf16* VT_, const float* PA_, const float* gate_up_, const float* gate_bias_,
-                                         float* SBUF_, float* DBUF_, bf16* A2_, int tid_in, int wave, int lane_in) {
+__device__ __forceinline__ void gla_local(LAS unsigned char* lds, int b, int item, const bf16* PROJ_, const bf16* VT_, const float* PA_, const float* gate_up_, const float* gate_bias_,
+                                          float* SBUF_, float* DBUF_, bf16* A2_, bf16* QGS_, int tid_in, int wave, int lane_in) {
     int tid = tid_in, lane = lane_in; asm volatile("" : "+v"(tid), "+v"(lane));
     const int h = item >> 5, seg = item & 31;
-    const int kd = tid & 127, tq = tid >> 7, fr = lane & 15, fq = lane >> 4, w = wave;
-    GlaLd L; gla_load<FULL>(L, b, h, seg * 256, PROJ_, VT_, PA_, tid);
+    const int w = wave;
+    GlaLd L; gla_load(L, b, h, seg * 256, PROJ_, VT_, PA_, tid);
     { LAS float* UP = (LAS float*)(lds + GL_UP);
 #pragma unroll
       for (int i = 0; i < 4; ++i) { const int idx = tid + 512 * i, r = idx >> 7, k2 = idx & 127; UP[k2 * 20 + r] = gate_up_[r * 512 + h * 128 + k2]; } }
-    const float bk = gate_bias_[h * 128 + kd];
+    const float bk = gate_bias_[h * 128 + (tid & 127)];
     f32x4 S[8][2];
 #pragma unroll
-    for (int mtk = 0; mtk < 8; ++mtk)
-#pragma unroll
-        for (int nt = 0; nt < 2; ++nt)
-#pragma unroll
-            for (int j = 0; j < 4; ++j) S[mtk][nt][j] = FULL ? ((const GAS float*)SBUF_)[((size_t)item * 64 + (mtk * 2 + nt) * 4 + j) * 512 + tid] : 0.f;
+    for (int mtk = 0; mtk < 8; ++mtk) { S[mtk][0] = (f32x4){0.f, 0.f, 0.f, 0.f}; S[mtk][1] = (f32x4){0.f, 0.f, 0.f, 0.f}; }
     float segsum = 0.f;
+    asm volatile("" :: "v"(bk), "v"(L.k[1]));
     const int tid_item = tid, lane_item = lane;
     for (int c = 0; c < 4; ++c) {
         const int tok0 = seg * 256 + c * 64;
         int tid = tid_item, lane = lane_item; asm volatile("" : "+v"(tid), "+v"(lane));
         const int kd = tid & 127, tq = tid >> 7, fr = lane & 15, fq = lane >> 4;
-        gla_stage<FULL>(L, lds, tid);
-        __syncthreads();
-        if (!FULL && c < 3) gla_load<FULL>(L, b, h, tok0 + 64, PROJ_, VT_, PA_, tid);
+        gla_stage(L, lds, tid);
+        __syncthreads();
+        if (c < 3) gla_load(L, b, h, tok0 + 64, PROJ_, VT_, PA_, tid);
         float cb[16];
         { const LAS f32x4* pl = (const LAS f32x4*)(lds + GL_PAL); float run = 0.f; float upr[16];
           { const LAS f32x4* up4 = (const LAS f32x4*)(lds + GL_UP + kd * 80);
@@ -565,20 +572,28 @@
         { const LAS float* GT = (const LAS float*)(lds + GL_GT);
 #pragma unroll
           for (int q = 0; q < 4; ++q) { const float gv = GT[q * 128 + kd]; tot += gv; off += (q < tq) ? gv : 0.f; } }
+        const float etot = __expf(tot), eseg = __expf(segsum);
         { float kdv[16];
-#pragma unroll
-          for (int i = 0; i < 16; ++i) { const int t = 16 * tq + i; const float bc = cb[i] + off; const float kf = bf2f(*(const LAS unsigned short*)(lds + GL_KR + t * 256 + kd * 2)); kdv[i] = kf * __expf(tot - bc);
-              if (FULL) { const float qf = bf2f(*(const LAS unsigned short*)(lds + GL_QR + t * 256 + kd * 2));
-                  *(LAS unsigned short*)(lds + GL_QG + t * 272 + kd * 2) = (unsigned short)f2bf(qf * __expf(bc));
-                  *(LAS unsigned short*)(lds + GL_KG + t * 272 + kd * 2) = (unsigned short)f2bf(kf * __expf(-bc)); } }
+          GAS bf16* qgs = (GAS bf16*)QGS_ + (size_t)(tok0 + 16 * tq) * 512 + h * 128 + kd;
+#pragma unroll
+          for (int i = 0; i < 16; i += 2) { const int t = 16 * tq + i; const float bc0 = cb[i] + off, bc1 = cb[i + 1] + off;
+              const float kf0 = bf2f(*(const LAS unsigned short*)(lds + GL_KR + t * 256 + kd * 2)), kf1 = bf2f(*(const LAS unsigned short*)(lds + GL_KR + (t + 1) * 256 + kd * 2));
+              const float en0 = __expf(-bc0), en1 = __expf(-bc1);
+              const float kg0 = kf0 * en0, kg1 = kf1 * en1; kdv[i] = kg0 * etot; kdv[i + 1] = kg1 * etot;
+              const float qf0 = bf2f(*(const LAS unsigned short*)(lds + GL_QR + t * 256 + kd * 2)), qf1 = bf2f(*(const LAS unsigned short*)(lds + GL_QR + (t + 1) * 256 + kd * 2));
+              const float qg0 = qf0 * __expf(bc0), qg1 = qf1 * __expf(bc1);
+              const unsigned qw = pg8::cvt_pk_bf16(qg0, qg1), kw = pg8::cvt_pk_bf16(kg0, kg1), sw = pg8::cvt_pk_bf16(qg0 * eseg, qg1 * eseg);
+              *(LAS unsigned short*)(lds + GL_QG + t * 272 + kd * 2) = (unsigned short)(qw & 0xffffu); *(LAS unsigned short*)(lds + GL_QG + (t + 1) * 272 + kd * 2) = (unsigned short)(qw >> 16);
+              *(LAS unsigned short*)(lds + GL_KG + t * 272 + kd * 2) = (unsigned short)(kw & 0xffffu); *(LAS unsigned short*)(lds + GL_KG + (t + 1) * 272 + kd * 2) = (unsigned short)(kw >> 16);
+              qgs[(size_t)i * 512] = (bf16)(sw & 0xffffu); qgs[(size_t)(i + 1) * 512] = (bf16)(sw >> 16); }
           float lo8[8], hi8[8];
 #pragma unroll
           for (int i = 0; i < 8; ++i) { lo8[i] = kdv[i]; hi8[i] = kdv[8 + i]; }
           *(LAS v4u*)(lds + GL_KDT + kd * 144 + tq * 32) = pg8::pack8(lo8); *(LAS v4u*)(lds + GL_KDT + kd * 144 + tq * 32 + 16) = pg8::pack8(hi8); }
-        if (tq == 0) ((LAS float*)(lds + GL_EB))[kd] = __expf(tot);
+        if (tq == 0) ((LAS float*)(lds + GL_EB))[kd] = etot;
         segsum += tot;
         __syncthreads();
-        if (FULL) {
+        {
             const int mt = w >> 1;
 #pragma unroll
             for (int sti = 0; sti < 2; ++sti) { const int st = 2 * (w & 1) + sti; f32x4 acc = (f32x4){0.f, 0.f, 0.f, 0.f};
@@ -600,73 +615,113 @@
 #pragma unroll
             for (int nt = 0; nt < 2; ++nt) vf[ks2][nt] = *(const LAS bf16x8_t*)(lds + GL_VTL + (32 * w + 16 * nt + fr) * 144 + (32 * ks2 + 8 * fq) * 2);
         f32x4 o[4][2];
-        if (FULL) {
-#pragma unroll
-            for (int mt = 0; mt < 4; ++mt) { o[mt][0] = (f32x4){0.f, 0.f, 0.f, 0.f}; o[mt][1] = (f32x4){0.f, 0.f, 0.f, 0.f}; }
-#pragma unroll
-            for (int ks = 0; ks < 4; ++ks) { bf16x8_t bfr[2];
-#pragma unroll
-                for (int nt = 0; nt < 2; ++nt) { v4u wv; wv.x = pg8::cvt_pk_bf16(S[2 * ks][nt][0], S[2 * ks][nt][1]); wv.y = pg8::cvt_pk_bf16(S[2 * ks][nt][2], S[2 * ks][nt][3]);
-                    wv.z = pg8::cvt_pk_bf16(S[2 * ks + 1][nt][0], S[2 * ks + 1][nt][1]); wv.w = pg8::cvt_pk_bf16(S[2 * ks + 1][nt][2], S[2 * ks + 1][nt][3]); bfr[nt] = __builtin_bit_cast(bf16x8_t, wv); }
-#pragma unroll
-                for (int mt = 0; mt < 4; ++mt) { const u32x2_t a0 = *(const LAS u32x2_t*)(lds + GL_QG + (16 * mt + fr) * 272 + (32 * ks + 4 * fq) * 2), a1 = *(const LAS u32x2_t*)(lds + GL_QG + (16 * mt + fr) * 272 + (32 * ks + 16 + 4 * fq) * 2);
-                    const v4u aw = (v4u){a0.x, a0.y, a1.x, a1.y}; const bf16x8_t af = __builtin_bit_cast(bf16x8_t, aw);
-                    o[mt][0] = __builtin_amdgcn_mfma_f32_16x16x32_bf16(af, bfr[0], o[mt][0], 0, 0, 0); o[mt][1] = __builtin_amdgcn_mfma_f32_16x16x32_bf16(af, bfr[1], o[mt][1], 0, 0, 0); } }
-#pragma unroll
-            for (int ks2 = 0; ks2 < 2; ++ks2)
-#pragma unroll
-                for (int mt = 0; mt < 4; ++mt) { const bf16x8_t pf = *(const LAS bf16x8_t*)(lds + GL_PL + (16 * mt + fr) * 144 + (32 * ks2 + 8 * fq) * 2);
-                    o[mt][0] = __builtin_amdgcn_mfma_f32_16x16x32_bf16(pf, vf[ks2][0], o[mt][0], 0, 0, 0); o[mt][1] = __builtin_amdgcn_mfma_f32_16x16x32_bf16(pf, vf[ks2][1], o[mt][1], 0, 0, 0); }
-        }
+#pragma unroll
+        for (int mt = 0; mt < 4; ++mt) { o[mt][0] = (f32x4){0.f, 0.f, 0.f, 0.f}; o[mt][1] = (f32x4){0.f, 0.f, 0.f, 0.f}; }
+#pragma unroll
+        for (int ks = 0; ks < 4; ++ks) { bf16x8_t bfr[2];
+#pragma unroll
+            for (int nt = 0; nt < 2; ++nt) { v4u wv; wv.x = pg8::cvt_pk_bf16(S[2 * ks][nt][0], S[2 * ks][nt][1]); wv.y = pg8::cvt_pk_bf16(S[2 * ks][nt][2], S[2 * ks][nt][3]);
+                wv.z = pg8::cvt_pk_bf16(S[2 * ks + 1][nt][0], S[2 * ks + 1][nt][1]); wv.w = pg8::cvt_pk_bf16(S[2 * ks + 1][nt][2], S[2 * ks + 1][nt][3]); bfr[nt] = __builtin_bit_cast(bf16x8_t, wv); }
+#pragma unroll
+            for (int mt = 0; mt < 4; ++mt) { const u32x2_t a0 = *(const LAS u32x2_t*)(lds + GL_QG + (16 * mt + fr) * 272 + (32 * ks + 4 * fq) * 2), a1 = *(const LAS u32x2_t*)(lds + GL_QG + (16 * mt + fr) * 272 + (32 * ks + 16 + 4 * fq) * 2);
+                const v4u aw = (v4u){a0.x, a0.y, a1.x, a1.y}; const bf16x8_t af = __builtin_bit_cast(bf16x8_t, aw);
+                o[mt][0] = __builtin_amdgcn_mfma_f32_16x16x32_bf16(bfr[0], af, o[mt][0], 0, 0, 0); o[mt][1] = __builtin_amdgcn_mfma_f32_16x16x32_bf16(bfr[1], af, o[mt][1], 0, 0, 0); } }
+#pragma unroll
+        for (int ks2 = 0; ks2 < 2; ++ks2)
+#pragma unroll
+            for (int mt = 0; mt < 4; ++mt) { const bf16x8_t pf = *(const LAS bf16x8_t*)(lds + GL_PL + (16 * mt + fr) * 144 + (32 * ks2 + 8 * fq) * 2);
+                o[mt][0] = __builtin_amdgcn_mfma_f32_16x16x32_bf16(vf[ks2][0], pf, o[mt][0], 0, 0, 0); o[mt][1] = __builtin_amdgcn_mfma_f32_16x16x32_bf16(vf[ks2][1], pf, o[mt][1], 0, 0, 0); }
 #pragma unroll
         for (int mtk = 0; mtk < 8; ++mtk) { const f32x4 eb = *(const LAS f32x4*)(lds + GL_EB + (16 * mtk + 4 * fq) * 4);
             S[mtk][0] = S[mtk][0] * eb; S[mtk][1] = S[mtk][1] * eb;
 #pragma unroll
             for (int ks2 = 0; ks2 < 2; ++ks2) { const bf16x8_t kf = *(const LAS bf16x8_t*)(lds + GL_KDT + (16 * mtk + fr) * 144 + (32 * ks2 + 8 * fq) * 2);
                 S[mtk][0] = __builtin_amdgcn_mfma_f32_16x16x32_bf16(kf, vf[ks2][0], S[mtk][0], 0, 0, 0); S[mtk][1] = __builtin_amdgcn_mfma_f32_16x16x32_bf16(kf, vf[ks2][1], S[mtk][1], 0, 0, 0); } }
-        if (FULL) {
-            if (c < 3) gla_load<FULL>(L, b, h, tok0 + 64, PROJ_, VT_, PA_, tid);
-#pragma unroll
-            for (int mt = 0; mt < 4; ++mt)
-#pragma unroll
-                for (int j = 0; j < 4; ++j) { float sq = o[mt][0][j] * o[mt][0][j] + o[mt][1][j] * o[mt][1][j];
-                    sq += __shfl_xor(sq, 1); sq += __shfl_xor(sq, 2); sq += __shfl_xor(sq, 4); sq += __shfl_xor(sq, 8);
-                    if (fr == 0) ((LAS float*)(lds + GL_SSQ))[w * 64 + 16 * mt + 4 * fq + j] = sq; }
-            __syncthreads();
-            if (tid < 64) { const LAS float* sp = (const LAS float*)(lds + GL_SSQ); float tsum = 0.f;
-#pragma unroll
-                for (int q = 0; q < 8; ++q) tsum += sp[q * 64 + tid];
-                ((LAS float*)(lds + GL_RS))[tid] = 1.0f / sqrtf(tsum * (1.0f / 256.0f) + EPS); }
-            __syncthreads();
-#pragma unroll
-            for (int mt = 0; mt < 4; ++mt) { const f32x4 rs = *(const LAS f32x4*)(lds + GL_RS + (16 * mt + 4 * fq) * 4);
-#pragma unroll
-                for (int j = 0; j < 4; ++j)
-#pragma unroll
-                    for (int nt = 0; nt < 2; ++nt) *(LAS unsigned short*)(lds + (16 * mt + 4 * fq + j) * 528 + (32 * w + 16 * nt + fr) * 2) = (unsigned short)f2bf(o[mt][nt][j] * rs[j]); }
-            __syncthreads();
-            v4u rg[4];
-#pragma unroll
-            for (int i = 0; i < 4; ++i) { const int piece = tid + 512 * i, t = piece >> 5, c8 = piece & 31; rg[i] = *(const GAS v4u*)((const GAS bf16*)PROJ_ + (size_t)(tok0 + t) * PLD + 5632 + h * 256 + c8 * 8); }
-#pragma unroll
-            for (int i = 0; i < 4; ++i) { const int piece = tid + 512 * i, t = piece >> 5, c8 = piece & 31; float ov[8], rv[8];
-                pg8::unpack8(*(const LAS v4u*)(lds + t * 528 + c8 * 16), ov); pg8::unpack8(rg[i], rv);
-#pragma unroll
-                for (int e = 0; e < 8; ++e) ov[e] *= rv[e];
-                *(GAS v4u*)((GAS bf16*)A2_ + (size_t)(b * SEQ + tok0 + t) * DM + h * 256 + c8 * 8) = pg8::pack8(ov); }
-        } else {
-            __syncthreads();
-        }
-    }
-    if (!FULL) {
-#pragma unroll
-        for (int mtk = 0; mtk < 8; ++mtk)
-#pragma unroll
-            for (int nt = 0; nt < 2; ++nt)
-#pragma unroll
-                for (int j = 0; j < 4; ++j) ((GAS float*)SBUF_)[((size_t)item * 64 + (mtk * 2 + nt) * 4 + j) * 512 + tid] = S[mtk][nt][j];
-        if (tq == 0) ((GAS float*)DBUF_)[item * 128 + kd] = __expf(segsum);
-    }
+        __syncthreads();
+#pragma unroll
+        for (int mt = 0; mt < 4; ++mt)
+#pragma unroll
+            for (int nt = 0; nt < 2; ++nt) { u32x2_t wv; wv.x = pg8::cvt_pk_bf16(o[mt][nt][0], o[mt][nt][1]); wv.y = pg8::cvt_pk_bf16(o[mt][nt][2], o[mt][nt][3]);
+                *(LAS u32x2_t*)(lds + (16 * mt + fr) * 528 + (32 * w + 16 * nt + 4 * fq) * 2) = wv; }
+        __syncthreads();
+#pragma unroll
+        for (int i = 0; i < 4; ++i) { const int piece = tid + 512 * i, t = piece >> 5, c8 = piece & 31;
+            *(GAS v4u*)((GAS bf16*)A2_ + (size_t)(b * SEQ + tok0 + t) * DM + h * 256 + c8 * 8) = *(const LAS v4u*)(lds + t * 528 + c8 * 16); }
+    }
+#pragma unroll
+    for (int mtk = 0; mtk < 8; ++mtk)
+#pragma unroll
+        for (int nt = 0; nt < 2; ++nt)
+#pragma unroll
+            for (int j = 0; j < 4; ++j) ((GAS float*)SBUF_)[((size_t)item * 64 + (mtk * 2 + nt) * 4 + j) * 512 + tid] = S[mtk][nt][j];
+    if ((tid >> 7) == 0) ((GAS float*)DBUF_)[item * 128 + (tid & 127)] = __expf(segsum);
+    __syncthreads();
+}
+constexpr int GF_QG = 0, GF_OL = 17408, GF_SSQ = 51200, GF_RS = 53248;
+__device__ __forceinline__ void gla_fix(LAS unsigned char* lds, int b, int unit, const bf16* PROJ_, const float* SBUF_, bf16* A2_, const bf16* QGS_, int tid_in, int wave, int lane_in) {
+    int tid = tid_in, lane = lane_in; asm volatile("" : "+v"(tid), "+v"(lane));
+    const int item = unit >> 1, half = unit & 1, h = item >> 5, seg = item & 31, w = wave, fr = lane & 15, fq = lane >> 4;
+    bf16x8_t bfr[4][2];
+#pragma unroll
+    for (int ks = 0; ks < 4; ++ks)
+#pragma unroll
+        for (int nt = 0; nt < 2; ++nt) { float sv[8];
+#pragma unroll
+            for (int j = 0; j < 4; ++j) { sv[j] = ((const GAS float*)SBUF_)[((size_t)item * 64 + ((2 * ks) * 2 + nt) * 4 + j) * 512 + tid]; sv[4 + j] = ((const GAS float*)SBUF_)[((size_t)item * 64 + ((2 * ks + 1) * 2 + nt) * 4 + j) * 512 + tid]; }
+            bfr[ks][nt] = __builtin_bit_cast(bf16x8_t, pg8::pack8(sv)); }
+    for (int cc = 0; cc < 2; ++cc) {
+        const int tok0 = seg * 256 + (2 * half + cc) * 64;
+        v4u rg[4], ol[4], qg[2];
+#pragma unroll
+        for (int i = 0; i < 4; ++i) { const int piece = tid + 512 * i, t = piece >> 5, c8 = piece & 31;
+            rg[i] = *(const GAS v4u*)((const GAS bf16*)PROJ_ + (size_t)(tok0 + t) * PLD + 5632 + h * 256 + c8 * 8);
+            ol[i] = *(const GAS v4u*)((const GAS bf16*)A2_ + (size_t)(b * SEQ + tok0 + t) * DM + h * 256 + c8 * 8); }
+#pragma unroll
+        for (int i = 0; i < 2; ++i) { const int piece = tid + 512 * i, t = piece >> 4, c16 = piece & 15; qg[i] = *(const GAS v4u*)((const GAS bf16*)QGS_ + (size_t)(tok0 + t) * 512 + h * 128 + c16 * 8); }
+        __syncthreads();
+#pragma unroll
+        for (int i = 0; i < 4; ++i) { const int piece = tid + 512 * i, t = piece >> 5, c8 = piece & 31; *(LAS v4u*)(lds + GF_OL + t * 528 + c8 * 16) = ol[i]; }
+#pragma unroll
+        for (int i = 0; i < 2; ++i) { const int piece = tid + 512 * i, t = piece >> 4, c16 = piece & 15; *(LAS v4u*)(lds + GF_QG + t * 272 + c16 * 16) = qg[i]; }
+        __syncthreads();
+        f32x4 o[4][2];
+#pragma unroll
+        for (int mt = 0; mt < 4; ++mt)
+#pragma unroll
+            for (int nt = 0; nt < 2; ++nt) { const u32x2_t wv = *(const LAS u32x2_t*)(lds + GF_OL + (16 * mt + fr) * 528 + (32 * w + 16 * nt + 4 * fq) * 2);
+                o[mt][nt] = (f32x4){pg8::bflo(wv.x), pg8::bfhi(wv.x), pg8::bflo(wv.y), pg8::bfhi(wv.y)}; }
+#pragma unroll
+        for (int ks = 0; ks < 4; ++ks)
+#pragma unroll
+            for (int mt = 0; mt < 4; ++mt) { const u32x2_t a0 = *(const LAS u32x2_t*)(lds + GF_QG + (16 * mt + fr) * 272 + (32 * ks + 4 * fq) * 2), a1 = *(const LAS u32x2_t*)(lds + GF_QG + (16 * mt + fr) * 272 + (32 * ks + 16 + 4 * fq) * 2);
+                const v4u aw = (v4u){a0.x, a0.y, a1.x, a1.y}; const bf16x8_t af = __builtin_bit_cast(bf16x8_t, aw);
+                o[mt][0] = __builtin_amdgcn_mfma_f32_16x16x32_bf16(bfr[ks][0], af, o[mt][0], 0, 0, 0); o[mt][1] = __builtin_amdgcn_mfma_f32_16x16x32_bf16(bfr[ks][1], af, o[mt][1], 0, 0, 0); }
+#pragma unroll
+        for (int mt = 0; mt < 4; ++mt) { float sq = 0.f;
+#pragma unroll
+            for (int j = 0; j < 4; ++j) sq += o[mt][0][j] * o[mt][0][j] + o[mt][1][j] * o[mt][1][j];
+            sq += __shfl_xor(sq, 16); sq += __shfl_xor(sq, 32);
+            if (fq == 0) ((LAS float*)(lds + GF_SSQ))[w * 64 + 16 * mt + fr] = sq; }
+        __syncthreads();
+        if (tid < 64) { const LAS float* sp = (const LAS float*)(lds + GF_SSQ); float tsum = 0.f;
+#pragma unroll
+            for (int q = 0; q < 8; ++q) tsum += sp[q * 64 + tid];
+            ((LAS float*)(lds + GF_RS))[tid] = 1.0f / sqrtf(tsum * (1.0f / 256.0f) + EPS); }
+        __syncthreads();
+#pragma unroll
+        for (int mt = 0; mt < 4; ++mt) { const float rs = ((const LAS float*)(lds + GF_RS))[16 * mt + fr];
+#pragma unroll
+            for (int nt = 0; nt < 2; ++nt) { u32x2_t wv; wv.x = pg8::cvt_pk_bf16(o[mt][nt][0] * rs, o[mt][nt][1] * rs); wv.y = pg8::cvt_pk_bf16(o[mt][nt][2] * rs, o[mt][nt][3] * rs);
+                *(LAS u32x2_t*)(lds + GF_OL + (16 * mt + fr) * 528 + (32 * w + 16 * nt + 4 * fq) * 2) = wv; } }
+        __syncthreads();
+#pragma unroll
+        for (int i = 0; i < 4; ++i) { const int piece = tid + 512 * i, t = piece >> 5, c8 = piece & 31; float ov[8], rv[8];
+            pg8::unpack8(*(const LAS v4u*)(lds + GF_OL + t * 528 + c8 * 16), ov); pg8::unpack8(rg[i], rv);
+#pragma unroll
+            for (int e2 = 0; e2 < 8; ++e2) ov[e2] *= rv[e2];
+            *(GAS v4u*)((GAS bf16*)A2_ + (size_t)(b * SEQ + tok0 + t) * DM + h * 256 + c8 * 8) = pg8::pack8(ov); }
+    }
+    __syncthreads();
 }
 
 __global__ void __launch_bounds__(NTHREADS, 2) fwd_kernel(Args a) {
@@ -687,15 +742,24 @@
     bf16* MIXED = (bf16*)(ws + WS_MIXED); bf16* UB = (bf16*)(ws + WS_U); bf16* GATES = (bf16*)a.out;
     const int lo = a.ph_lo, hi = a.ph_hi; const int repm = a.rep;
     if (tid < 16) ((LAS unsigned*)(lds + LDS_BARST))[tid] = 0u;
-    if (bx == 0 && a.ph_lo == 0) for (int i = tid; i < XCD_BAR_WORDS; i += NTHREADS) ((unsigned*)(ws + WS_BAR))[i] = 0u;
     __syncthreads();
+    if (a.ph_lo < 0) grid.sync();
+    if (a.ph_lo == 0) {
+        unsigned* bw = (unsigned*)(ws + WS_BAR);
+        if (bx == 0) { for (int i = tid; i < 4032; i += NTHREADS) bw[i] = 0u;
+            asm volatile("s_waitcnt vmcnt(0)" ::: "memory"); __syncthreads();
+            if (tid == 0) { __builtin_amdgcn_fence(__ATOMIC_RELEASE, "agent"); asm volatile("s_waitcnt vmcnt(0)" ::: "memory"); __hip_atomic_store(bw + 4064, 0x600DBA55u, __ATOMIC_RELAXED, __HIP_MEMORY_SCOPE_AGENT); } }
+        if (tid == 0) { unsigned sp_ = 0; while (xb_ld(bw + 4064) != 0x600DBA55u) { __builtin_amdgcn_s_sleep(1); if (++sp_ > (1u << 22)) break; }
+            __builtin_amdgcn_fence(__ATOMIC_ACQUIRE, "agent"); asm volatile("s_waitcnt vmcnt(0)" ::: "memory");
+            (void)xb_add(bw + XB_XCNT(xb_xcc_id()), 1u); }
+        __syncthreads();
+    }
 #define NREP(bit) (REPMASK ? (((repm >> (bit)) & 1) + 1) : 1)
 #define IN(k) (lo <= (k) && (k) < hi)
 #define LAUNDER(p) asm volatile("" : "+s"(p))
 #define XBAR_OBJ(bb) XcdBarrier bb; bb.bar = (unsigned*)(ws + WS_BAR); bb.x = xb_xcc_id(); bb.st = (volatile LAS unsigned*)(lds + LDS_BARST)
 #define SYNC(k) do { if (IN(k) && IN((k) + 1)) { asm volatile("s_waitcnt vmcnt(0) lgkmcnt(0)" ::: "memory"); \
-        if ((k) == 0) { grid.sync(); if (threadIdx.x == 0) (void)xb_add((unsigned*)(ws + WS_BAR) + XB_XCNT(xb_xcc_id()), 1u); } \
-        else { XBAR_OBJ(bb_); for (int rs_ = 0; rs_ < NREP(8); ++rs_) xcd_barrier(bb_); } } } while (0)
+        XBAR_OBJ(bb_); for (int rs_ = 0; rs_ < NREP(8); ++rs_) xcd_barrier(bb_); } } while (0)
 
     if (IN(0)) for (int rep_ = 0; rep_ < NREP(0); ++rep_) {
         LAS float* scr = (LAS float*)(lds + 81920 + wave * 8448);
@@ -750,10 +814,11 @@
         __syncthreads();
     }
     SYNC(0);
+    if (bx == 0 && tid == 0 && a.ph_lo == 0) __hip_atomic_store((unsigned*)(ws + WS_BAR) + 4064, 0u, __ATOMIC_RELAXED, __HIP_MEMORY_SCOPE_AGENT);
 
     for (int bq = 0; bq < 2; ++bq) {
         int b = bq; LAUNDER(b);
-        const int p1 = 1 + 4 * b;
+        const int p1 = 1 + 3 * b;
         if (IN(p1)) for (int rep_ = 0; rep_ < NREP(1); ++rep_) {
             pg8::Gemm g{XB + (size_t)b * SEQ * DM, WIN, SEQ, N1, DM}; pg8::StaticOrder S; S.init(SEQ, N1, G, bx);
             pg8::EpiProj E{PROJ, VT, GATES + (size_t)b * SEQ * 2048, R1 + b * SEQ, bgate_bias};
@@ -763,9 +828,28 @@
         int tid_ = threadIdx.x; asm volatile("" : "+v"(tid_)); const int lane_ = tid_ & 63; const int wave_ = __builtin_amdgcn_readfirstlane(tid_ >> 6); int bx_ = bx; LAUNDER(bx_);
         const float* gate_up_ = gate_up; const float* gate_bias_ = gate_bias; const float* PA_ = PA; const bf16* PROJ_ = PROJ; const bf16* VT_ = VT; bf16* A1_ = A1; bf16* A2_ = A2; const float* gq_ = gq; const float* gk_ = gk;
         float* SBUF_ = (float*)(ws + WS_XB); float* DBUF_ = (float*)(ws + WS_MISC + 2 * MiB); float* ML_ = (float*)(ws + WS_MISC);
+        bf16* QGS_ = (b == 0) ? (A1 + (size_t)SEQ * 512) : (bf16*)(ws + 247 * MiB);
+        LAUNDER(QGS_);
         LAUNDER(gate_up_); LAUNDER(gate_bias_); LAUNDER(PA_); LAUNDER(PROJ_); LAUNDER(VT_); LAUNDER(A1_); LAUNDER(A2_); LAUNDER(gq_); LAUNDER(gk_); LAUNDER(SBUF_); LAUNDER(DBUF_); LAUNDER(ML_);
         if (IN(p1 + 1)) {
-            if (bx_ < 128) for (int rep_ = 0; rep_ < NREP(2); ++rep_) { gla_item<false>(lds, b, bx_, PROJ_, VT_, PA_, gate_up_, gate_bias_, SBUF_, DBUF_, A2_, tid_, wave_, lane_); }
+            if (bx_ < 128) { for (int rep_ = 0; rep_ < NREP(2); ++rep_) { gla_local(lds, b, bx_, PROJ_, VT_, PA_, gate_up_, gate_bias_, SBUF_, DBUF_, A2_, QGS_, tid_, wave_, lane_); }
+                asm volatile("s_waitcnt vmcnt(0) lgkmcnt(0)" ::: "memory"); __syncthreads();
+                if (tid_ == 0) { unsigned* cw = (unsigned*)(ws + WS_BAR) + 3520 + 64 * b;
+                    __builtin_amdgcn_fence(__ATOMIC_RELEASE, "agent"); asm volatile("s_waitcnt vmcnt(0)" ::: "memory");
+                    (void)xb_add(cw, 1u);
+                    unsigned sp_ = 0; while (xb_ld(cw) < 128u) { __builtin_amdgcn_s_sleep(1); if (++sp_ > (1u << 22)) break; }
+                    __builtin_amdgcn_fence(__ATOMIC_ACQUIRE, "agent"); asm volatile("s_waitcnt vmcnt(0)" ::: "memory"); }
+                __syncthreads();
+#pragma unroll 1
+                for (int e2 = 0; e2 < 2; ++e2) { const int gid = bx_ * NTHREADS + tid_ + e2 * 65536;
+                    const int h = gid >> 15, r = (gid >> 9) & 63, tl = gid & 511; const int kdr = 16 * (r >> 3) + 4 * ((tl & 63) >> 4) + (r & 3);
+                    float loc[32], dec[32];
+#pragma unroll
+                    for (int sg = 0; sg < 32; ++sg) { loc[sg] = ((const GAS float*)SBUF_)[((size_t)(h * 32 + sg) * 64 + r) * 512 + tl]; dec[sg] = ((const GAS float*)DBUF_)[(h * 32 + sg) * 128 + kdr]; }
+                    float cur = 0.f;
+#pragma unroll
+                    for (int sg = 0; sg < 32; ++sg) { ((GAS float*)SBUF_)[((size_t)(h * 32 + sg) * 64 + r) * 512 + tl] = cur; cur = dec[sg] * cur + loc[sg]; } }
+            }
             {
                 float gkr[8], gqr[16];
 #pragma unroll
@@ -773,29 +857,31 @@
 #pragma unroll
                 for (int i = 0; i < 8; ++i) { gqr[i] = gq_[8 * (lane_ >> 4) + i]; gqr[8 + i] = gq_[32 + 8 * (lane_ >> 4) + i]; }
                 bf16* PROJW = (bf16*)PROJ_;
-                const int first = bx_ < 128 ? bx_ : 640 + (bx_ - 128), cnt = bx_ < 128 ? 5 : 7;
+                asm volatile("" :: "v"(gkr[7]), "v"(gqr[15]));
+                const int first = bx_ < 128 ? bx_ : (bx_ - 128), cnt = bx_ < 128 ? 0 : 12;
                 const int nrep_ = NREP(7);
-                for (int rep_ = 0; rep_ < nrep_; ++rep_)
-                for (int k = 0; k < cnt; ++k) { const int it = first + 128 * k;
-                    AttnRegs R; attn_prefetch(R, PROJ_, it, tid_, wave_, lane_);
-                    __syncthreads();
-                    attn_stage(R, lds, gkr, tid_);
-                    __syncthreads();
-                    attn_compute(R, lds, PROJW, ML_, gqr, it, wave_, lane_, rep_ == nrep_ - 1);
+                for (int rep_ = 0; rep_ < nrep_; ++rep_) {
+                    AttnKQ R; if (cnt > 0) attn_load_kq(R, PROJ_, first, tid_, wave_, lane_);
+                    for (int k = 0; k < cnt; ++k) { const int it = first + 128 * k;
+                        __syncthreads();
+                        attn_stage_k(R, lds, gkr, tid_);
+                        v4u Vr[4]; attn_load_v(Vr, PROJ_, it, tid_);
+                        const v4u q0 = R.q[0], q1 = R.q[1];
+                        __syncthreads();
+                        f32x4 sc[9]; float mx, den; attn_scores(sc, mx, den, q0, q1, lds, gqr, it, wave_, lane_);
+                        attn_stage_v(Vr, lds, tid_);
+                        __syncthreads();
+                        if (k + 1 < cnt) attn_load_kq(R, PROJ_, it + 128, tid_, wave_, lane_);
+                        attn_pv(sc, mx, den, lds, PROJW, ML_, it, wave_, lane_, rep_ == nrep_ - 1);
+                    }
                 }
             }
         }
         SYNC(p1 + 1);
         if (IN(p1 + 2)) {
-            { const int gid = bx_ * NTHREADS + tid_;
-              if (gid < 4 * 64 * 512) { const int h = gid >> 15, r = (gid >> 9) & 63, tl = gid & 511; const int kdr = 16 * (r >> 3) + 4 * ((tl & 63) >> 4) + (r & 3);
-                float loc[32], dec[32];
-#pragma unroll
-                for (int sg = 0; sg < 32; ++sg) { loc[sg] = ((const GAS float*)SBUF_)[((size_t)(h * 32 + sg) * 64 + r) * 512 + tl]; dec[sg] = ((const GAS float*)DBUF_)[(h * 32 + sg) * 128 + kdr]; }
-                float cur = 0.f;
-#pragma unroll
-                for (int sg = 0; sg < 32; ++sg) { ((GAS float*)SBUF_)[((size_t)(h * 32 + sg) * 64 + r) * 512 + tl] = cur; cur = dec[sg] * cur + loc[sg]; } } }
+            for (int rep_ = 0; rep_ < NREP(3); ++rep_) { gla_fix(lds, b, bx_, PROJ_, SBUF_, A2_, QGS_, tid_, wave_, lane_); }
             {
+            for (int rep_ = 0; rep_ < NREP(9); ++rep_) {
                 for (int idx = bx_ * NTHREADS + tid_; idx < SEQ * 64; idx += G * NTHREADS) {
                     const int t = idx >> 6, slot = (idx >> 3) & 7, c8 = idx & 7;
                     float m[3], dn[3];
@@ -815,28 +901,25 @@
                     *(GAS v4u*)((GAS bf16*)A1_ + (size_t)(b * SEQ + t) * 512 + slot * 64 + c8 * 8) = pg8::pack8(acc);
                 }
             }
+            }
         }
         SYNC(p1 + 2);
-        if (IN(p1 + 3)) {
-            if (bx_ < 128) for (int rep_ = 0; rep_ < NREP(3); ++rep_) { gla_item<true>(lds, b, bx_, PROJ_, VT_, PA_, gate_up_, gate_bias_, SBUF_, DBUF_, A2_, tid_, wave_, lane_); __syncthreads(); }
-        }
-        SYNC(p1 + 3);
-    }
-    if (IN(9)) for (int rep_ = 0; rep_ < NREP(4); ++rep_) {
+    }
+    if (IN(7)) for (int rep_ = 0; rep_ < NREP(4); ++rep_) {
         { pg8::Gemm g{A1, WA, MTOK, DM, 512}; pg8::StaticOrder S; S.init(MTOK, DM, G, bx); pg8::EpiBranch E{MIXED, GATES, 0, 0};
           pg8::gemm_phase<pg8::EpiBranch, pg8::StaticOrder, true, true>(lds, g, S, E); }
         __syncthreads();
         { pg8::Gemm g{A2, WB, MTOK, DM, 1024}; pg8::StaticOrder S; S.init(MTOK, DM, G, bx); pg8::EpiBranch E{MIXED, GATES, 1024, 1};
           pg8::gemm_phase<pg8::EpiBranch, pg8::StaticOrder, true, true>(lds, g, S, E); }
     }
+    SYNC(7);
+    if (IN(8)) for (int rep_ = 0; rep_ < NREP(5); ++rep_) { pg8::Gemm g{MIXED, WO, MTOK, DM, 1024}; pg8::StaticOrder S; S.init(MTOK, DM, G, bx); pg8::EpiOut1 E{x, a.out, XB, SS2};
+        pg8::gemm_phase<pg8::EpiOut1, pg8::StaticOrder, true, true>(lds, g, S, E); }
+    SYNC(8);
+    if (IN(9)) for (int rep_ = 0; rep_ < NREP(6); ++rep_) { pg8::Gemm g{XB, WUP, MTOK, FF, 1024}; pg8::StaticOrder S; S.init(MTOK, FF, G, bx); pg8::EpiUp E{UB, SS2};
+        pg8::gemm_phase<pg8::EpiUp, pg8::StaticOrder, true, true>(lds, g, S, E); }
     SYNC(9);
-    if (IN(10)) for (int rep_ = 0; rep_ < NREP(5); ++rep_) { pg8::Gemm g{MIXED, WO, MTOK, DM, 1024}; pg8::StaticOrder S; S.init(MTOK, DM, G, bx); pg8::EpiOut1 E{x, a.out, XB, SS2};
-        pg8::gemm_phase<pg8::EpiOut1, pg8::StaticOrder, true, true>(lds, g, S, E); }
-    SYNC(10);
-    if (IN(11)) for (int rep_ = 0; rep_ < NREP(6); ++rep_) { pg8::Gemm g{XB, WUP, MTOK, FF, 1024}; pg8::StaticOrder S; S.init(MTOK, FF, G, bx); pg8::EpiUp E{UB, SS2};
-        pg8::gemm_phase<pg8::EpiUp, pg8::StaticOrder, true, true>(lds, g, S, E); }
-    SYNC(11);
-    if (IN(12)) { pg8::Gemm g{UB, WDN, MTOK, DM, FF}; pg8::StaticOrder S; S.init(MTOK, DM, G, bx); pg8::EpiDown E{a.out};
+    if (IN(10)) { pg8::Gemm g{UB, WDN, MTOK, DM, FF}; pg8::StaticOrder S; S.init(MTOK, DM, G, bx); pg8::EpiDown E{a.out};
         pg8::gemm_phase<pg8::EpiDown, pg8::StaticOrder, true, true>(lds, g, S, E); }
 #undef IN
 #undef SYNC
@@ -857,7 +940,7 @@
     if (grid < 0) return;
     Args a{};
     for (int i = 0; i < 15; ++i) a.in[i] = (const float*)d_in[i];
-    a.out = (float*)d_out; a.ws = (unsigned char*)d_ws; a.ph_lo = 0; a.ph_hi = 13; a.rep = REPMASK; a.pad = 0;
+    a.out = (float*)d_out; a.ws = (unsigned char*)d_ws; a.ph_lo = 0; a.ph_hi = 11; a.rep = REPMASK; a.pad = 0;
     void* args[] = {&a};
     hipError_t e = hipLaunchCooperativeKernel((const void*)fwd_kernel, dim3(grid), dim3(NTHREADS), args, LDS_BYTES, stream);
     if (e != hipSuccess) fprintf(stderr, "cooperative launch failed: %s (grid %d)\n", hipGetErrorString(e), grid);
```

Result: faster. 1.032 ms (-6.0%).
